# Kernel optimization log

Measured on AMD Instinct MI355X. Metric: run time of the kernel, lower is better.

The kernel has to match this reference:

```python
"""Hybrid retention / HGRN2 diffusion backbone: one inference step that serves
(i) a context-encoding pass and (ii) a denoising pass with the same weights.

Inputs:
  x_prompt   (BATCH, SEQ, D_MODEL)          context tokens of BATCH new requests
  x_sample   (DEC_BATCH, DEC_SEQ, D_MODEL)  noisy latent tokens, flattened grid of GRID_W columns
  state_ret  (DEC_BATCH, DEPTH, 2, RET_HEADS, RET_DK, RET_DV)  cached final context retention states [fwd, bwd]
  state_hgrn (DEC_BATCH, DEPTH, 2, HG_HEADS, HG_DK, HG_DV)     cached final context HGRN2 states [fwd, bwd]
  c          (DEC_BATCH, D_MODEL)  conditioning vectors of the denoising requests
  c_ctx      (D_MODEL,)            learned constant modulation vector of context tokens
  followed by the layer weights (leading dim DEPTH).
Output tuple:
  (y_prompt       (BATCH, SEQ, D_MODEL),
   y_sample       (DEC_BATCH, DEC_SEQ, D_MODEL),
   new_state_ret  (BATCH, DEPTH, 2, RET_HEADS, RET_DK, RET_DV),
   new_state_hgrn (BATCH, DEPTH, 2, HG_HEADS, HG_DK, HG_DV))
"""
import jax, jax.numpy as jnp
from jax import lax
import numpy as np

D_MODEL = 1024
BATCH = 16
SEQ = 256
DEPTH = 1
DEC_BATCH = 4
DEC_SEQ = 2048

GRID_W = 64
RET_HEADS = 4
RET_DK = 128
RET_DV = 256
RET_CHUNK = 128
HG_HEADS = 8
HG_DK = 128
HG_DV = 128
HG_CHUNK = 32
D_FF = 2816
N_MOD = 9
ROPE_BASE = 10000.0
EPS = 1e-6
RET_QK = RET_HEADS * RET_DK
RET_V = RET_HEADS * RET_DV
HG_KW = HG_HEADS * HG_DK
HG_VW = HG_HEADS * HG_DV
SPLITS = (RET_QK, RET_QK, RET_V, RET_V, HG_KW, HG_KW, HG_KW, HG_VW, HG_VW, D_MODEL, D_MODEL)
IN_WIDTH = sum(SPLITS)


def rms_norm(x, w):
    xf = x.astype(jnp.float32)
    y = xf * lax.rsqrt(jnp.mean(xf * xf, axis=-1, keepdims=True) + EPS)
    return (y * w.astype(jnp.float32)).astype(x.dtype)


def head_rms(x):
    return x * lax.rsqrt(jnp.mean(x * x, axis=-1, keepdims=True) + EPS)


def modulate(x, shift, scale):
    return x * (1.0 + scale) + shift


def swiglu(h, w13, w2):
    a, b = jnp.split(h @ w13, 2, axis=-1)
    return (jax.nn.silu(a) * b) @ w2


def rope_2d(x, n_tokens):
    rows = n_tokens // GRID_W
    r, cl = jnp.meshgrid(jnp.arange(rows), jnp.arange(GRID_W), indexing='ij')
    r = r.reshape(-1).astype(jnp.float32)
    cl = cl.reshape(-1).astype(jnp.float32)
    half = x.shape[-1] // 2
    quarter = half // 2
    inv_freq = ROPE_BASE ** (-jnp.arange(quarter, dtype=jnp.float32) / quarter)

    def rot(xh, pos):
        ang = pos[:, None] * inv_freq[None, :]
        cos = jnp.cos(ang)[None, :, None, :]
        sin = jnp.sin(ang)[None, :, None, :]
        x1, x2 = jnp.split(xh, 2, axis=-1)
        return jnp.concatenate([x1 * cos - x2 * sin, x2 * cos + x1 * sin], axis=-1)

    return jnp.concatenate([rot(x[..., :half], r), rot(x[..., half:], cl)], axis=-1)


def to_chunks(x, chunk):
    b, n = x.shape[:2]
    return x.reshape(b, n // chunk, chunk, *x.shape[2:]).swapaxes(0, 1)


def from_chunks(y):
    n, b, chunk = y.shape[:3]
    return y.swapaxes(0, 1).reshape(b, n * chunk, *y.shape[3:])


def retention_scan(q, k, v, log_g, s0):
    '''Chunkwise retention, one direction. q,k (B,L,H,Dk), v (B,L,H,Dv), log_g (H,), s0 (B,H,Dk,Dv).'''
    C = RET_CHUNK
    idx = jnp.arange(C, dtype=jnp.float32)
    diff = idx[:, None] - idx[None, :]
    causal = diff >= 0
    dmat = jnp.where(causal[None], jnp.exp(jnp.where(causal, diff, 0.0)[None] * log_g[:, None, None]), 0.0)
    q_dec = jnp.exp((idx + 1.0)[:, None] * log_g[None, :])
    k_dec = jnp.exp((C - 1.0 - idx)[:, None] * log_g[None, :])
    c_dec = jnp.exp(C * log_g)

    def step(s, inp):
        qc, kc, vc = inp
        scores = jnp.einsum('bihd,bjhd->bhij', qc, kc) * dmat[None]
        o = (jnp.einsum('bhij,bjhe->bihe', scores, vc)
             + jnp.einsum('bihd,bhde->bihe', qc * q_dec[None, :, :, None], s))
        s = c_dec[None, :, None, None] * s + jnp.einsum('bjhd,bjhe->bhde', kc * k_dec[None, :, :, None], vc)
        return s, o

    s_fin, o = lax.scan(step, s0, (to_chunks(q, C), to_chunks(k, C), to_chunks(v, C)))
    return from_chunks(o), s_fin


def gla_scan(q, k, v, log_f, s0):
    '''Chunkwise HGRN2 recurrence S_t = diag(f_t) S_{t-1} + k_t v_t^T, o_t = S_t^T q_t.
    q,k,log_f (B,L,H,K), v (B,L,H,V), s0 (B,H,K,V).'''
    C = HG_CHUNK
    tri = jnp.tril(jnp.ones((C, C), dtype=bool))[None, :, :, None, None]

    def step(s, inp):
        qc, kc, vc, gc = inp
        b = jnp.cumsum(gc, axis=1)
        diff = b[:, :, None] - b[:, None, :]
        dec = jnp.where(tri, jnp.exp(jnp.where(tri, diff, 0.0)), 0.0)
        a = jnp.einsum('bthk,bshk,btshk->bhts', qc, kc, dec)
        o = jnp.einsum('bhts,bshv->bthv', a, vc) + jnp.einsum('bthk,bhkv->bthv', qc * jnp.exp(b), s)
        b_last = b[:, -1]
        s = (jnp.exp(b_last)[..., None] * s
             + jnp.einsum('bshk,bshv->bhkv', kc * jnp.exp(b_last[:, None] - b), vc))
        return s, o

    s_fin, o = lax.scan(step, s0, (to_chunks(q, C), to_chunks(k, C), to_chunks(v, C), to_chunks(log_f, C)))
    return from_chunks(o), s_fin


def flip(t):
    return jnp.flip(t, axis=1)


def mixer(h, s0_ret, s0_hg, use_rope, lp):
    '''Parallel retention and HGRN2 branches on the same input h (B,L,D).'''
    f32 = jnp.float32
    B, L, _ = h.shape
    proj = h @ lp['w_in']
    cuts = np.cumsum(SPLITS)[:-1].tolist()
    rq, rk, rv, rg, hq, hff, hfb, hi, hog, gr, gh = jnp.split(proj, cuts, axis=-1)

    rq = rq.reshape(B, L, RET_HEADS, RET_DK).astype(f32)
    rk = rk.reshape(B, L, RET_HEADS, RET_DK).astype(f32)
    rv = rv.reshape(B, L, RET_HEADS, RET_DV).astype(f32)
    if use_rope:
        rq = rope_2d(rq, L)
        rk = rope_2d(rk, L)
    rk = rk * (RET_DK ** -0.5)
    log_gam = jax.nn.log_sigmoid(lp['ret_decay'].astype(f32))
    of, sf = retention_scan(rq, rk, rv, log_gam[0], s0_ret[:, 0])
    ob, sb = retention_scan(flip(rq), flip(rk), flip(rv), log_gam[1], s0_ret[:, 1])
    o_ret = head_rms(of + flip(ob)).reshape(B, L, RET_V) * jax.nn.silu(rg.astype(f32))
    y_ret = o_ret.astype(h.dtype) @ lp['w_ret_proj']

    q = jax.nn.silu(hq.reshape(B, L, HG_HEADS, HG_DK).astype(f32)) * (HG_DK ** -0.5)
    iv = hi.reshape(B, L, HG_HEADS, HG_DV).astype(f32)
    lb = lp['lb'].reshape(2, HG_HEADS, HG_DK)
    f_f = lb[0] + (1.0 - lb[0]) * jax.nn.sigmoid(hff.reshape(B, L, HG_HEADS, HG_DK).astype(f32))
    f_b = lb[1] + (1.0 - lb[1]) * jax.nn.sigmoid(hfb.reshape(B, L, HG_HEADS, HG_DK).astype(f32))
    of2, sf2 = gla_scan(q, 1.0 - f_f, iv, jnp.log(f_f), s0_hg[:, 0])
    ob2, sb2 = gla_scan(flip(q), flip(1.0 - f_b), flip(iv), flip(jnp.log(f_b)), s0_hg[:, 1])
    o_hg = head_rms(of2 + flip(ob2)) * lp['hg_norm_w'].astype(f32).reshape(HG_HEADS, HG_DV)
    o_hg = o_hg.reshape(B, L, HG_VW) * jax.nn.silu(hog.astype(f32))
    y_hg = o_hg.astype(h.dtype) @ lp['w_hg_proj']

    merged = jax.nn.sigmoid(gr) * y_ret + jax.nn.sigmoid(gh) * y_hg
    out = merged @ lp['w_o']
    return out, jnp.stack([sf, sb], axis=1), jnp.stack([sf2, sb2], axis=1)


def trunk_layer(x, mod, s0_ret, s0_hg, use_rope, lp):
    sh1, sc1, g1, sh2, sc2, g2, sh3, sc3, g3 = jnp.split(mod, N_MOD, axis=-1)
    nw = lp['norm_w']
    x = x + 0.5 * g1 * swiglu(modulate(rms_norm(x, nw[0]), sh1, sc1), lp['ffn1_w13'], lp['ffn1_w2'])
    mix, s_ret, s_hg = mixer(modulate(rms_norm(x, nw[1]), sh2, sc2), s0_ret, s0_hg, use_rope, lp)
    x = x + g2 * mix
    x = x + 0.5 * g3 * swiglu(modulate(rms_norm(x, nw[2]), sh3, sc3), lp['ffn2_w13'], lp['ffn2_w2'])
    return x, s_ret, s_hg


def setup_inputs(seed: int = 0) -> dict:
    key = jax.random.key(seed)
    ks = jax.random.split(key, 24)
    f32 = jnp.float32

    def nrm(k, shape, scale):
        return jax.random.normal(k, shape, f32) * scale

    ret_base = jnp.asarray(np.log(2.0 ** (5.0 + np.arange(RET_HEADS)) - 1.0), f32)
    return {
        'x_prompt': nrm(ks[0], (BATCH, SEQ, D_MODEL), 1.0),
        'x_sample': nrm(ks[1], (DEC_BATCH, DEC_SEQ, D_MODEL), 1.0),
        'state_ret': nrm(ks[2], (DEC_BATCH, DEPTH, 2, RET_HEADS, RET_DK, RET_DV), 0.5),
        'state_hgrn': nrm(ks[3], (DEC_BATCH, DEPTH, 2, HG_HEADS, HG_DK, HG_DV), 0.5),
        'c': nrm(ks[4], (DEC_BATCH, D_MODEL), 1.0),
        'c_ctx': nrm(ks[5], (D_MODEL,), 1.0),
        'ada_w': nrm(ks[6], (DEPTH, D_MODEL, N_MOD * D_MODEL), 0.5 * D_MODEL ** -0.5),
        'ada_b': nrm(ks[7], (DEPTH, N_MOD * D_MODEL), 0.01),
        'norm_w': 1.0 + nrm(ks[8], (DEPTH, 3, D_MODEL), 0.01),
        'ffn1_w13': nrm(ks[9], (DEPTH, D_MODEL, 2 * D_FF), D_MODEL ** -0.5),
        'ffn1_w2': nrm(ks[10], (DEPTH, D_FF, D_MODEL), D_FF ** -0.5),
        'ffn2_w13': nrm(ks[11], (DEPTH, D_MODEL, 2 * D_FF), D_MODEL ** -0.5),
        'ffn2_w2': nrm(ks[12], (DEPTH, D_FF, D_MODEL), D_FF ** -0.5),
        'w_in': nrm(ks[13], (DEPTH, D_MODEL, IN_WIDTH), D_MODEL ** -0.5),
        'ret_decay': ret_base[None, None, :] + nrm(ks[14], (DEPTH, 2, RET_HEADS), 0.1),
        'hg_lb_logits': nrm(ks[15], (2, DEPTH + 1, HG_KW), 0.1),
        'hg_norm_w': 1.0 + nrm(ks[16], (DEPTH, HG_VW), 0.01),
        'w_ret_proj': nrm(ks[17], (DEPTH, RET_V, D_MODEL), RET_V ** -0.5),
        'w_hg_proj': nrm(ks[18], (DEPTH, HG_VW, D_MODEL), HG_VW ** -0.5),
        'w_o': nrm(ks[19], (DEPTH, D_MODEL, D_MODEL), D_MODEL ** -0.5),
        'final_norm_w': 1.0 + nrm(ks[20], (D_MODEL,), 0.01),
    }


def reference(x_prompt, x_sample, state_ret, state_hgrn, c, c_ctx, ada_w, ada_b, norm_w,
              ffn1_w13, ffn1_w2, ffn2_w13, ffn2_w2, w_in, ret_decay, hg_lb_logits, hg_norm_w,
              w_ret_proj, w_hg_proj, w_o, final_norm_w):
    f32 = jnp.float32
    lb_all = jnp.cumsum(jax.nn.softmax(hg_lb_logits.astype(f32), axis=1), axis=1)
    bp = x_prompt.shape[0]
    zero_ret = jnp.zeros((bp, 2, RET_HEADS, RET_DK, RET_DV), f32)
    zero_hg = jnp.zeros((bp, 2, HG_HEADS, HG_DK, HG_DV), f32)
    xp, xs = x_prompt, x_sample
    new_ret, new_hg = [], []
    for l in range(DEPTH):
        lp = {
            'norm_w': norm_w[l], 'ffn1_w13': ffn1_w13[l], 'ffn1_w2': ffn1_w2[l],
            'ffn2_w13': ffn2_w13[l], 'ffn2_w2': ffn2_w2[l], 'w_in': w_in[l],
            'ret_decay': ret_decay[l], 'lb': lb_all[:, l], 'hg_norm_w': hg_norm_w[l],
            'w_ret_proj': w_ret_proj[l], 'w_hg_proj': w_hg_proj[l], 'w_o': w_o[l],
        }
        mod_ctx = (jax.nn.silu(c_ctx) @ ada_w[l] + ada_b[l])[None, None, :]
        mod_lat = (jax.nn.silu(c) @ ada_w[l] + ada_b[l])[:, None, :]
        xp, s_ret, s_hg = trunk_layer(xp, mod_ctx, zero_ret, zero_hg, False, lp)
        new_ret.append(s_ret)
        new_hg.append(s_hg)
        xs, _, _ = trunk_layer(xs, mod_lat, state_ret[:, l].astype(f32), state_hgrn[:, l].astype(f32), True, lp)
    y_prompt = rms_norm(xp, final_norm_w)
    y_sample = rms_norm(xs, final_norm_w)
    new_state_ret = jnp.stack(new_ret, axis=1).astype(x_prompt.dtype)
    new_state_hgrn = jnp.stack(new_hg, axis=1).astype(x_prompt.dtype)
    return (y_prompt, y_sample, new_state_ret, new_state_hgrn)
```

## Files before the change

### kernel.hip

```cpp
#include <hip/hip_runtime.h>
#include <hip/hip_cooperative_groups.h>
#include <cstdint>
#include <cstdio>
namespace cg = cooperative_groups;

#define DEVI __device__ __forceinline__
#define LAS __attribute__((address_space(3)))
#define GAS __attribute__((address_space(1)))

constexpr int D = 1024, MP = 4096, MS = 8192, MT = 12288, FF = 2816, NPROJ = 8192, NMOD = 9 * 1024;
constexpr int PASS_ROWS = 4096;
constexpr float EPS = 1e-6f;
constexpr int C_RQ = 0, C_RK = 512, C_RV = 1024, C_RG = 2048, C_HQ = 3072, C_GF = 4096, C_GB = 5120, C_HI = 6144, C_HOG = 7168;
constexpr int W_GR = 8192, WIN_N = 10240;
constexpr float QK_SCALE = 0.08838834764831845f;

constexpr size_t MiB = 1u << 20;
constexpr size_t WS_MOD = 0;
constexpr size_t WS_LB = 192 * 1024;
constexpr size_t WS_ROPE = 200 * 1024;
constexpr size_t WS_W13A = 1 * MiB, WS_W2A = 12 * MiB, WS_W13B = 18 * MiB, WS_W2B = 29 * MiB;
constexpr size_t WS_WIN = 35 * MiB, WS_WG = 51 * MiB, WS_WR = 55 * MiB, WS_WH = 57 * MiB, WS_WO = 59 * MiB;
constexpr size_t WS_H = 61 * MiB;
constexpr size_t WS_ORET = 85 * MiB, WS_OHG = 109 * MiB;
constexpr size_t WS_PROJ = 133 * MiB;
constexpr size_t WS_ST = 199 * MiB;

typedef unsigned short bf16_t;
typedef float f32x4 __attribute__((ext_vector_type(4)));
typedef float f32x2 __attribute__((ext_vector_type(2)));
typedef unsigned u32x4 __attribute__((ext_vector_type(4)));
typedef unsigned u32x2 __attribute__((ext_vector_type(2)));
typedef short bf16x8 __attribute__((ext_vector_type(8)));

struct P {
    const float* in[21];
    float* out;
    unsigned char* ws;
    int lo, hi;
};

DEVI float bf2f(bf16_t v) { return __uint_as_float(((unsigned)v) << 16); }
DEVI unsigned f2bf(float f) { unsigned u = __float_as_uint(f); return (u + 0x7fffu + ((u >> 16) & 1u)) >> 16; }
typedef __bf16 bf16x2_t __attribute__((ext_vector_type(2)));
DEVI unsigned pk2(float lo, float hi) { bf16x2_t v; v[0] = (__bf16)lo; v[1] = (__bf16)hi; return __builtin_bit_cast(unsigned, v); }
DEVI float bflo(unsigned w) { return __uint_as_float(w << 16); }
DEVI float bfhi(unsigned w) { return __uint_as_float(w & 0xffff0000u); }
DEVI float sigmoidf_(float x) { return 1.0f / (1.0f + __expf(-x)); }
DEVI float siluf_(float x) { return x / (1.0f + __expf(-x)); }
DEVI int mod_row(int m) { return m < MP ? 0 : 1 + ((m - MP) >> 11); }

typedef LAS unsigned char* ldsp;
#define HYBRID 0
namespace pg8 {
#define PG8_LAS __attribute__((address_space(3)))
typedef unsigned short bf16_t;
typedef short bf16x8 __attribute__((ext_vector_type(8)));
typedef float f32x4 __attribute__((ext_vector_type(4)));
typedef unsigned u32x4 __attribute__((ext_vector_type(4)));
constexpr int BM = 256, BK = 64, HALF = 128, HTB = HALF * BK * 2  , STAGE_BYTES = 8 * HTB, NXCD = 8, WGM = 8;

__host__ __device__ __forceinline__ int lds_byte(int r, int c) { const int st = (r >> 4) * 2 + (c >> 5), rr = r & 15, cc = c & 31, ob = rr * 64 + cc * 2; return st * 1024 + (ob ^ (((ob >> 9) & 1) << 5)); }
__host__ __device__ __forceinline__ void stage_rc(int b, int& R, int& C) { const int st = b / 1024, sb = b % 1024, swz = sb ^ (((sb >> 9) & 1) << 5); R = (st >> 1) * 16 + swz / 64; C = (st & 1) * 32 + (swz % 64) / 2; }
__host__ __device__ __forceinline__ int perm32(int rho) { const int n = rho >> 4, i = rho & 15; return 8 * (i >> 2) + 4 * n + (i & 3); }

struct Unit { int pm, pn; };
struct Gemm { const bf16_t* A; const bf16_t* Bt; int M, N, K; };

struct StaticOrder {
    int nM, nN, nwg, G, c;
    __host__ __device__ void init(int M, int N, int G_, int c_) { nM = M / BM; nN = N / BM; nwg = nM * nN; G = G_; c = c_; }
    __host__ __device__ bool next(int i, Unit& u) const {
        const long L = (long)i * G + c; if (L >= nwg) return false;
        int wgid = (int)L; { const int q = nwg / NXCD, r = nwg % NXCD, xcd = wgid % NXCD, off = wgid / NXCD; wgid = (xcd < r ? xcd * (q + 1) : r * (q + 1) + (xcd - r) * q) + off; }
        const int nig = WGM * nN, gid = wgid / nig, fm = gid * WGM, gsz = (nM - fm) < WGM ? (nM - fm) : WGM;
        u.pm = fm + ((wgid % nig) % gsz); u.pn = (wgid % nig) / gsz; return true;
    }
    __device__ __forceinline__ void a_ready(const Unit&) const {}
    __device__ __forceinline__ void done(const Unit&) const {}
};


struct EpiSwiglu {
    static constexpr bool PERM = true, AFTER_DRAIN = false, HAS_MID = false;
    bf16_t* act;
    __device__ __forceinline__ void mid(f32x4 (&)[2][2][4][2], const Unit&, int, int, int, int) const {}
    __device__ __forceinline__ void operator()(const f32x4 (&acc)[2][2][4][2], const Unit& u, int wr, int wc, int fr, int fq) const {
        const int row0 = u.pm * BM + wr * 64 + fr, col0 = u.pn * 128 + wc * 32 + 8 * fq;
#pragma unroll
        for (int ai = 0; ai < 2; ++ai)
#pragma unroll
            for (int m = 0; m < 4; ++m) {
                float v[8];
#pragma unroll
                for (int n = 0; n < 2; ++n)
#pragma unroll
                    for (int e = 0; e < 4; ++e) { const float a = acc[ai][0][m][n][e], b = acc[ai][1][m][n][e]; v[n * 4 + e] = a / (1.0f + __expf(-a)) * b; }
                u32x4 w; w.x = ::pk2(v[0], v[1]); w.y = ::pk2(v[2], v[3]); w.z = ::pk2(v[4], v[5]); w.w = ::pk2(v[6], v[7]);
                *(u32x4*)(act + (size_t)(row0 + ai * HALF + m * 16) * 2816 + col0) = w;
            }
    }
};
struct EpiResid {
    static constexpr bool PERM = false, AFTER_DRAIN = false, HAS_MID = false;
    const float* xp; const float* xs; float* out; const float* mod; int gidx; float scale;
    __device__ __forceinline__ void mid(f32x4 (&)[2][2][4][2], const Unit&, int, int, int, int) const {}
    __device__ __forceinline__ void operator()(const f32x4 (&acc)[2][2][4][2], const Unit& u, int wr, int wc, int fr, int fq) const {
        const int rowt = u.pm * BM, row0 = rowt + wr * 64 + fr, col0 = u.pn * BM + wc * 32 + 4 * fq;
        const float* gate = mod + (size_t)(rowt < 4096 ? 0 : 1 + ((rowt - 4096) >> 11)) * 9216 + gidx * 1024;
        const float* xb = rowt < 4096 ? xp : xs - (size_t)4096 * 1024;
#pragma unroll
        for (int bj = 0; bj < 2; ++bj)
#pragma unroll
            for (int n = 0; n < 2; ++n) {
                const int c = col0 + bj * HALF + n * 16;
                const f32x4 g4 = *(const f32x4*)(gate + c) * scale;
#pragma unroll
                for (int ai = 0; ai < 2; ++ai)
#pragma unroll
                    for (int m = 0; m < 4; ++m) { const size_t off = (size_t)(row0 + ai * HALF + m * 16) * 1024 + c;
                        const f32x4 xin = *(const f32x4*)(xb + off); *(f32x4*)(out + off) = xin + g4 * acc[ai][bj][m][n]; }
            }
    }
};
struct EpiWin {
    static constexpr bool PERM = true, AFTER_DRAIN = false, HAS_MID = false;
    bf16_t* PR; const float* lb; const float* rope; int pass;
    __device__ __forceinline__ void mid(f32x4 (&)[2][2][4][2], const Unit&, int, int, int, int) const {}
    __device__ __forceinline__ void operator()(const f32x4 (&acc)[2][2][4][2], const Unit& u, int wr, int wc, int fr, int fq) const {
        const int row0 = u.pm * BM + wr * 64 + fr;
        if (u.pn < 4) {
            const int hh = wc >> 1, part = wc & 1, i0 = 8 * fq;
            const float sc = u.pn >= 2 ? 0.08838834764831845f : 1.0f;
#pragma unroll
            for (int ai = 0; ai < 2; ++ai)
#pragma unroll
                for (int m = 0; m < 4; ++m) {
                    const int row = row0 + ai * HALF + m * 16;
                    float cs[8], sn[8];
                    if (pass > 0) { const int t = row & 2047; const int pos = part ? (t & 63) : (t >> 6);
                        const f32x4* rp = (const f32x4*)(rope + (size_t)(pos * 32 + i0) * 2);
#pragma unroll
                        for (int q = 0; q < 4; ++q) { const f32x4 r4 = rp[q]; cs[2 * q] = r4[0]; sn[2 * q] = r4[1]; cs[2 * q + 1] = r4[2]; sn[2 * q + 1] = r4[3]; } }
                    else {
#pragma unroll
                        for (int q = 0; q < 8; ++q) { cs[q] = 1.0f; sn[q] = 0.0f; } }
                    float y1[8], y2[8];
#pragma unroll
                    for (int e = 0; e < 8; ++e) { const float x1 = acc[ai][0][m][e >> 2][e & 3], x2 = acc[ai][1][m][e >> 2][e & 3];
                        y1[e] = (x1 * cs[e] - x2 * sn[e]) * sc; y2[e] = (x2 * cs[e] + x1 * sn[e]) * sc; }
                    bf16_t* dst = PR + (size_t)row * 8192 + u.pn * BM + 128 * hh + 64 * part + i0;
                    u32x4 w; w.x = ::pk2(y1[0], y1[1]); w.y = ::pk2(y1[2], y1[3]); w.z = ::pk2(y1[4], y1[5]); w.w = ::pk2(y1[6], y1[7]);
                    *(u32x4*)dst = w;
                    w.x = ::pk2(y2[0], y2[1]); w.y = ::pk2(y2[2], y2[3]); w.z = ::pk2(y2[4], y2[5]); w.w = ::pk2(y2[6], y2[7]);
                    *(u32x4*)(dst + 32) = w;
                }
        } else {
            const int seg = u.pn >> 2;
#pragma unroll
            for (int bj = 0; bj < 2; ++bj) {
                const int col = u.pn * BM + bj * HALF + wc * 32 + 8 * fq;
                float l[8];
                if (seg == 4 || seg == 5) {
                    const f32x4 l0 = *(const f32x4*)(lb + (col - 4096)), l1 = *(const f32x4*)(lb + (col - 4096) + 4);
#pragma unroll
                    for (int e = 0; e < 4; ++e) { l[e] = l0[e]; l[4 + e] = l1[e]; }
                } else {
#pragma unroll
                    for (int e = 0; e < 8; ++e) l[e] = 0.f;
                }
#pragma unroll
                for (int ai = 0; ai < 2; ++ai)
#pragma unroll
                    for (int m = 0; m < 4; ++m) {
                        float v[8];
#pragma unroll
                        for (int e = 0; e < 8; ++e) { float x = acc[ai][bj][m][e >> 2][e & 3];
                            if (seg == 2 || seg == 7) x = x / (1.0f + __expf(-x));
                            else if (seg == 3) x = x / (1.0f + __expf(-x)) * 0.08838834764831845f;
                            else if (seg == 4 || seg == 5) x = __logf(l[e] + (1.0f - l[e]) / (1.0f + __expf(-x)));
                            v[e] = x; }
                        u32x4 w; w.x = ::pk2(v[0], v[1]); w.y = ::pk2(v[2], v[3]); w.z = ::pk2(v[4], v[5]); w.w = ::pk2(v[6], v[7]);
                        *(u32x4*)(PR + (size_t)(row0 + ai * HALF + m * 16) * 8192 + col) = w;
                    }
            }
        }
    }
};
struct EpiGates {
    static constexpr bool PERM = true, AFTER_DRAIN = false, HAS_MID = false;
    bf16_t* G;
    __device__ __forceinline__ void mid(f32x4 (&)[2][2][4][2], const Unit&, int, int, int, int) const {}
    __device__ __forceinline__ void operator()(const f32x4 (&acc)[2][2][4][2], const Unit& u, int wr, int wc, int fr, int fq) const {
        const int row0 = u.pm * BM + wr * 64 + fr;
#pragma unroll
        for (int bj = 0; bj < 2; ++bj) {
            const int col = u.pn * BM + bj * HALF + wc * 32 + 8 * fq;
#pragma unroll
            for (int ai = 0; ai < 2; ++ai)
#pragma unroll
                for (int m = 0; m < 4; ++m) {
                    float v[8];
#pragma unroll
                    for (int e = 0; e < 8; ++e) v[e] = 1.0f / (1.0f + __expf(-acc[ai][bj][m][e >> 2][e & 3]));
                    u32x4 w; w.x = ::pk2(v[0], v[1]); w.y = ::pk2(v[2], v[3]); w.z = ::pk2(v[4], v[5]); w.w = ::pk2(v[6], v[7]);
                    *(u32x4*)(G + (size_t)(row0 + ai * HALF + m * 16) * 2048 + col) = w;
                }
        }
    }
};
struct EpiMergeA {
    static constexpr bool PERM = false, AFTER_DRAIN = false, HAS_MID = false;
    const bf16_t* G; float* T;
    __device__ __forceinline__ void mid(f32x4 (&)[2][2][4][2], const Unit&, int, int, int, int) const {}
    __device__ __forceinline__ void operator()(const f32x4 (&acc)[2][2][4][2], const Unit& u, int wr, int wc, int fr, int fq) const {
        const int row0 = u.pm * BM + wr * 64 + fr, col0 = u.pn * BM + wc * 32 + 4 * fq;
#pragma unroll
        for (int ai = 0; ai < 2; ++ai)
#pragma unroll
            for (int m = 0; m < 4; ++m) { const size_t row = (size_t)(row0 + ai * HALF + m * 16);
#pragma unroll
                for (int bj = 0; bj < 2; ++bj)
#pragma unroll
                    for (int n = 0; n < 2; ++n) { const int c = col0 + bj * HALF + n * 16;
                        const u32x2 g = *(const u32x2*)(G + row * 2048 + c);
                        f32x4 v = acc[ai][bj][m][n]; v[0] *= ::bflo(g.x); v[1] *= ::bfhi(g.x); v[2] *= ::bflo(g.y); v[3] *= ::bfhi(g.y);
                        *(f32x4*)(T + row * 1024 + c) = v; } }
    }
};
struct EpiMergeB {
    static constexpr bool PERM = false, AFTER_DRAIN = false, HAS_MID = false;
    const bf16_t* G; const float* T; bf16_t* Mg;
    __device__ __forceinline__ void mid(f32x4 (&)[2][2][4][2], const Unit&, int, int, int, int) const {}
    __device__ __forceinline__ void operator()(const f32x4 (&acc)[2][2][4][2], const Unit& u, int wr, int wc, int fr, int fq) const {
        const int row0 = u.pm * BM + wr * 64 + fr, col0 = u.pn * BM + wc * 32 + 4 * fq;
#pragma unroll
        for (int ai = 0; ai < 2; ++ai)
#pragma unroll
            for (int m = 0; m < 4; ++m) { const size_t row = (size_t)(row0 + ai * HALF + m * 16);
#pragma unroll
                for (int bj = 0; bj < 2; ++bj)
#pragma unroll
                    for (int n = 0; n < 2; ++n) { const int c = col0 + bj * HALF + n * 16;
                        const u32x2 g = *(const u32x2*)(G + row * 2048 + 1024 + c);
                        f32x4 v = acc[ai][bj][m][n]; const f32x4 t = *(const f32x4*)(T + row * 1024 + c);
                        v[0] = v[0] * ::bflo(g.x) + t[0]; v[1] = v[1] * ::bfhi(g.x) + t[1]; v[2] = v[2] * ::bflo(g.y) + t[2]; v[3] = v[3] * ::bfhi(g.y) + t[3];
                        u32x2 w; w.x = ::pk2(v[0], v[1]); w.y = ::pk2(v[2], v[3]);
                        *(u32x2*)(Mg + row * 1024 + c) = w; } }
    }
};

template <class Epi, class Sched, bool ALIGN_EPI = false, bool SP2 = false>
__device__ __forceinline__ void gemm_phase(PG8_LAS unsigned char* lds, const Gemm g, const Sched& S, const Epi& E) {
    int tid_ = threadIdx.x; asm volatile("" : "+v"(tid_)); const int tid = tid_, wid = __builtin_amdgcn_readfirstlane(tid >> 6), lane = tid & 63, wr = wid >> 2, wc = wid & 3, fr = lane & 15, fq = lane >> 4;
    const int K = g.K, nt = K / BK;
    unsigned voffA[2], voffB[2];
#pragma unroll
    for (int i = 0; i < 2; ++i) { int R, C; stage_rc(tid * 16 + i * 8192, R, C); const int Rb = Epi::PERM ? ((R & ~31) + perm32(R & 31)) : R;
        voffA[i] = (unsigned)(R * K + C) * 2u; voffB[i] = (unsigned)(Rb * K + C) * 2u; }
    const size_t kstep = (size_t)(BK * 2);
    const size_t hstep = (size_t)HALF * K * 2;
    const size_t tstep = 2 * hstep;
    const unsigned ldsw = (unsigned)wid * 1024u;
    const int aoff = lds_byte(wr * 64 + fr, fq * 8), boff = lds_byte(wc * 32 + fr, fq * 8);
#define PG8_SA(b, h) (((b) * 2 + (h)) * HTB)
#define PG8_SB(b, h) ((4 + (b) * 2 + (h)) * HTB)
#define PG8_STAGE(bufoff, gbase, voff) do { _Pragma("unroll") for (int _i = 0; _i < 2; ++_i) \
        __builtin_amdgcn_global_load_lds((const unsigned*)((const char*)(gbase) + (voff)[_i]), (PG8_LAS unsigned*)(lds + (bufoff) + ldsw + _i * 8192), 16, 0, 0); } while (0)
#define PG8_LDA(dst, b, h) do { _Pragma("unroll") for (int m = 0; m < 4; ++m) _Pragma("unroll") for (int k = 0; k < 2; ++k) dst[m][k] = *(const PG8_LAS bf16x8*)(lds + PG8_SA(b, h) + aoff + m * 2048 + k * 1024); } while (0)
#define PG8_LDB(dst, b, h) do { _Pragma("unroll") for (int n = 0; n < 2; ++n) _Pragma("unroll") for (int k = 0; k < 2; ++k) dst[n][k] = *(const PG8_LAS bf16x8*)(lds + PG8_SB(b, h) + boff + n * 2048 + k * 1024); } while (0)
#define PG8_MMA(ai, bj, At, Bt) do { __builtin_amdgcn_s_setprio(1); _Pragma("unroll") for (int m = 0; m < 4; ++m) _Pragma("unroll") for (int n = 0; n < 2; ++n) _Pragma("unroll") for (int k = 0; k < 2; ++k) \
        acc[ai][bj][m][n] = __builtin_amdgcn_mfma_f32_16x16x32_bf16(Bt[n][k], At[m][k], acc[ai][bj][m][n], 0, 0, 0); __builtin_amdgcn_s_setprio(0); } while (0)
#define PG8_WAIT_V(n) asm volatile("s_waitcnt vmcnt(" #n ")" ::: "memory")
#define PG8_WAIT_L(n) asm volatile("s_waitcnt lgkmcnt(" #n ")" ::: "memory")
#define PG8_BAR __builtin_amdgcn_s_barrier()
#define PG8_SCHED __builtin_amdgcn_sched_barrier(0)
    Unit cur, nxt; int ui = 0;
    if (!S.next(0, cur)) return;
    f32x4 acc[2][2][4][2];
#pragma unroll
    for (int a = 0; a < 2; ++a)
#pragma unroll
        for (int b = 0; b < 2; ++b)
#pragma unroll
            for (int m = 0; m < 4; ++m)
#pragma unroll
                for (int n = 0; n < 2; ++n) acc[a][b][m][n] = (f32x4){0.f, 0.f, 0.f, 0.f};
    bf16x8 At[4][2], B0[2][2], B1[2][2];
    const char* cA = (const char*)g.A + (size_t)cur.pm * tstep; const char* cB = (const char*)g.Bt + (size_t)cur.pn * tstep;
    S.a_ready(cur);
    if constexpr (SP2) {
        PG8_STAGE(PG8_SB(0, 0), cB, voffB); PG8_STAGE(PG8_SB(0, 1), cB + hstep, voffB); PG8_STAGE(PG8_SA(0, 0), cA, voffA); PG8_STAGE(PG8_SA(0, 1), cA + hstep, voffA);
        if (wr == 1) PG8_BAR;
        PG8_WAIT_V(2); PG8_BAR;
        PG8_STAGE(PG8_SB(1, 0), cB + kstep, voffB); PG8_STAGE(PG8_SA(1, 0), cA + kstep, voffA); PG8_STAGE(PG8_SB(1, 1), cB + hstep + kstep, voffB);
        PG8_WAIT_V(6); PG8_BAR;
    } else {
        PG8_STAGE(PG8_SB(0, 0), cB, voffB); PG8_STAGE(PG8_SA(0, 0), cA, voffA); PG8_STAGE(PG8_SB(0, 1), cB + hstep, voffB); PG8_STAGE(PG8_SA(0, 1), cA + hstep, voffA);
        if (wr == 1) PG8_BAR;
        PG8_WAIT_V(4); PG8_BAR;
        PG8_STAGE(PG8_SB(1, 0), cB + kstep, voffB); PG8_STAGE(PG8_SA(1, 0), cA + kstep, voffA); PG8_STAGE(PG8_SB(1, 1), cB + hstep + kstep, voffB);
        PG8_WAIT_V(6); PG8_BAR;
    }
    for (;;) {
        const bool has_next = S.next(ui + 1, nxt);
        const char* nA = has_next ? (const char*)g.A + (size_t)nxt.pm * tstep : cA; const char* nB = has_next ? (const char*)g.Bt + (size_t)nxt.pn * tstep : cB;
        for (int t = 0; t < nt; t += 2) {
            if constexpr (Epi::HAS_MID) { if (t == (nt >> 1)) E.mid(acc, cur, wr, wc, fr, fq); }
            const bool last = (t == nt - 2);
            const char* a1 = cA + (size_t)(t + 1) * kstep;
            const char* a2 = last ? nA : cA + (size_t)(t + 2) * kstep; const char* b2 = last ? nB : cB + (size_t)(t + 2) * kstep;
            const char* a3 = a2 + kstep; const char* b3 = b2 + kstep;
            if (last && has_next) S.a_ready(nxt);
            if constexpr (SP2) {
            PG8_LDB(B0, 0, 0); PG8_LDB(B1, 0, 1); PG8_SCHED; PG8_LDA(At, 0, 0); PG8_STAGE(PG8_SA(1, 1), a1 + hstep, voffA);
            PG8_WAIT_V(8); PG8_WAIT_L(0); PG8_BAR; PG8_MMA(0, 0, At, B0); PG8_MMA(0, 1, At, B1); PG8_BAR; PG8_SCHED;
            PG8_LDA(At, 0, 1); PG8_STAGE(PG8_SB(0, 0), b2, voffB); PG8_STAGE(PG8_SB(0, 1), b2 + hstep, voffB); PG8_STAGE(PG8_SA(0, 0), a2, voffA);
            PG8_WAIT_V(8); PG8_WAIT_L(0); PG8_BAR; PG8_MMA(1, 0, At, B0); PG8_MMA(1, 1, At, B1); PG8_BAR; PG8_SCHED;
            PG8_LDB(B0, 1, 0); PG8_LDB(B1, 1, 1); PG8_SCHED; PG8_LDA(At, 1, 0); PG8_STAGE(PG8_SA(0, 1), a2 + hstep, voffA);
            PG8_WAIT_V(8); PG8_WAIT_L(0); PG8_BAR; PG8_MMA(0, 0, At, B0); PG8_MMA(0, 1, At, B1); PG8_BAR; PG8_SCHED;
            PG8_LDA(At, 1, 1); PG8_STAGE(PG8_SB(1, 0), b3, voffB); PG8_STAGE(PG8_SB(1, 1), b3 + hstep, voffB); PG8_STAGE(PG8_SA(1, 0), a3, voffA);
            PG8_WAIT_V(8); PG8_WAIT_L(0); PG8_BAR; PG8_MMA(1, 0, At, B0); PG8_MMA(1, 1, At, B1); PG8_BAR; PG8_SCHED;
            } else {
            PG8_LDB(B0, 0, 0); PG8_SCHED; PG8_LDA(At, 0, 0); PG8_STAGE(PG8_SA(1, 1), a1 + hstep, voffA);
            PG8_WAIT_L(8); PG8_BAR; PG8_WAIT_L(0); PG8_MMA(0, 0, At, B0); PG8_BAR; PG8_SCHED;
            PG8_LDB(B1, 0, 1); PG8_STAGE(PG8_SB(0, 0), b2, voffB);
            PG8_BAR; PG8_WAIT_L(0); PG8_MMA(0, 1, At, B1); PG8_BAR;
            PG8_LDA(At, 0, 1); PG8_STAGE(PG8_SA(0, 0), a2, voffA);
            PG8_BAR; PG8_WAIT_L(0); PG8_MMA(1, 0, At, B0); PG8_BAR; PG8_SCHED;
            PG8_STAGE(PG8_SB(0, 1), b2 + hstep, voffB);
            PG8_WAIT_V(6); PG8_BAR; PG8_MMA(1, 1, At, B1); PG8_BAR;
            PG8_LDB(B0, 1, 0); PG8_SCHED; PG8_LDA(At, 1, 0); PG8_STAGE(PG8_SA(0, 1), a2 + hstep, voffA);
            PG8_WAIT_L(8); PG8_BAR; PG8_WAIT_L(0); PG8_MMA(0, 0, At, B0); PG8_BAR; PG8_SCHED;
            PG8_LDB(B1, 1, 1); PG8_STAGE(PG8_SB(1, 0), b3, voffB);
            PG8_BAR; PG8_WAIT_L(0); PG8_MMA(0, 1, At, B1); PG8_BAR;
            PG8_LDA(At, 1, 1); PG8_STAGE(PG8_SA(1, 0), a3, voffA);
            PG8_BAR; PG8_WAIT_L(0); PG8_MMA(1, 0, At, B0); PG8_BAR; PG8_SCHED;
            PG8_STAGE(PG8_SB(1, 1), b3 + hstep, voffB);
            PG8_WAIT_V(6); PG8_BAR; PG8_MMA(1, 1, At, B1); PG8_BAR;
            }
        }
        if constexpr (ALIGN_EPI) { if (wr == 0) PG8_BAR; }
        if constexpr (!Epi::AFTER_DRAIN) { E(acc, cur, wr, wc, fr, fq); S.done(cur); }
        if (!has_next) break;
#pragma unroll
        for (int a = 0; a < 2; ++a)
#pragma unroll
            for (int b = 0; b < 2; ++b)
#pragma unroll
                for (int m = 0; m < 4; ++m)
#pragma unroll
                    for (int n = 0; n < 2; ++n) acc[a][b][m][n] = (f32x4){0.f, 0.f, 0.f, 0.f};
        cur = nxt; cA = nA; cB = nB; ++ui;
        if constexpr (ALIGN_EPI) { if (wr == 1) PG8_BAR; }
    }
    PG8_WAIT_V(0);
    if constexpr (!ALIGN_EPI) { if (wr == 0) PG8_BAR; }
    PG8_BAR;
    if constexpr (Epi::AFTER_DRAIN) { E.fused(acc, cur, wr, wc, fr, fq, lds, wid, lane); S.done(cur); }
#undef PG8_SA
#undef PG8_SB
#undef PG8_STAGE
#undef PG8_LDA
#undef PG8_LDB
#undef PG8_MMA
#undef PG8_WAIT_V
#undef PG8_WAIT_L
#undef PG8_BAR
#undef PG8_SCHED
}
}

typedef float f32x16 __attribute__((ext_vector_type(16)));
constexpr size_t WS_RST = WS_ST;
constexpr size_t WS_HST = WS_ST + 16 * MiB;
constexpr size_t WS_HD = WS_ST + 48 * MiB;
constexpr size_t OUT_RET = (size_t)MT * D, OUT_HG = OUT_RET + (size_t)16 * 2 * 4 * 128 * 256;

DEVI bf16x8 ldfrag(ldsp base, int stride, int row, int k0, int hh) { return *(const LAS bf16x8*)(base + row * stride + (k0 + 8 * hh) * 2); }
template <int NX> DEVI void mma_nx1(f32x16 (&acc)[NX], ldsp X, int xs, int x0, ldsp Y, int ys, int y0, int ksteps, int r, int hh) {
    for (int s = 0; s < ksteps; ++s) {
        const bf16x8 b = ldfrag(Y, ys, y0 + r, 16 * s, hh);
#pragma unroll
        for (int t = 0; t < NX; ++t) { const bf16x8 a = ldfrag(X, xs, x0 + 32 * t + r, 16 * s, hh); acc[t] = __builtin_amdgcn_mfma_f32_32x32x16_bf16(a, b, acc[t], 0, 0, 0); }
    }
}
template <int NX> DEVI void zero_acc(f32x16 (&acc)[NX]) {
#pragma unroll
    for (int t = 0; t < NX; ++t)
#pragma unroll
        for (int i = 0; i < 16; ++i) acc[t][i] = 0.f;
}
DEVI void stage_nat(ldsp dst, int ls, const bf16_t* src, size_t gstride, int rows, int lc, int tid) {
    const int n = rows << lc;
    for (int u = tid; u < n; u += 512) { const int rr = u >> lc, c = u & ((1 << lc) - 1);
        const u32x4 v = *(const u32x4*)(src + (size_t)rr * gstride + c * 8);
        *(LAS u32x4*)(dst + rr * ls + c * 16) = v; }
}
template <class F> DEVI void stage_tr(ldsp dst, int ls, const bf16_t* src, size_t gstride, int T, int ncol, int tid, F scale) {
    const int lane = tid & 63, wv = tid >> 6, nbj = T >> 5, nbc = ncol >> 5;
    for (int blk = wv; blk < nbj * nbc; blk += 8) {
        const int bj = blk % nbj, bc = blk / nbj, jp = bj * 16 + (lane & 15), cc = bc * 4 + (lane >> 4);
        const u32x4 v0 = *(const u32x4*)(src + (size_t)(2 * jp) * gstride + cc * 8), v1 = *(const u32x4*)(src + (size_t)(2 * jp + 1) * gstride + cc * 8);
        const float s0 = scale(2 * jp), s1 = scale(2 * jp + 1);
#pragma unroll
        for (int q = 0; q < 4; ++q) {
            *(LAS unsigned*)(dst + (cc * 8 + 2 * q) * ls + jp * 4) = pk2(bflo(v0[q]) * s0, bflo(v1[q]) * s1);
            *(LAS unsigned*)(dst + (cc * 8 + 2 * q + 1) * ls + jp * 4) = pk2(bfhi(v0[q]) * s0, bfhi(v1[q]) * s1);
        }
    }
}
DEVI float log2_gamma(const P& p, int dir, int h) { const float rd = p.in[14][dir * 4 + h]; return -log2f(1.0f + expf(-rd)); }
DEVI u32x2 pack4(const f32x16& a, int g) { u32x2 w; w.x = pk2(a[4 * g], a[4 * g + 1]); w.y = pk2(a[4 * g + 2], a[4 * g + 3]); return w; }

DEVI void ret_stage_a(const P& p, ldsp lds, int pass, int item, int tid) {
    const int cg = item >> 2, h = item & 3, lane = tid & 63, w = __builtin_amdgcn_readfirstlane(tid >> 6), r = lane & 31, hh = lane >> 5;
    const bf16_t* PR = (const bf16_t*)(p.ws + WS_PROJ) + (size_t)(cg * 128) * NPROJ;
    const float lgf = log2_gamma(p, 0, h), lgb = log2_gamma(p, 1, h);
    ldsp vT = lds, kfT = lds + 69632, kbT = lds + 104448;
    stage_tr(vT, 272, PR + C_RV + h * 256, NPROJ, 128, 256, tid, [](int) { return 1.0f; });
    stage_tr(kfT, 272, PR + C_RK + h * 128, NPROJ, 128, 128, tid, [lgf](int j) { return exp2f(lgf * (float)(127 - j)); });
    stage_tr(kbT, 272, PR + C_RK + h * 128, NPROJ, 128, 128, tid, [lgb](int j) { return exp2f(lgb * (float)j); });
    __syncthreads();
#pragma unroll 1
    for (int dir = 0; dir < 2; ++dir) {
        f32x16 acc[4]; zero_acc(acc);
        mma_nx1<4>(acc, dir ? kbT : kfT, 272, 0, vT, 272, 32 * w, 8, r, hh);
        bf16_t* ST = (bf16_t*)(p.ws + WS_RST) + ((size_t)(cg * 4 + h) * 2 + dir) * 32768 + (size_t)(32 * w + r) * 128;
#pragma unroll
        for (int t = 0; t < 4; ++t)
#pragma unroll
            for (int g = 0; g < 4; ++g) *(u32x2*)(ST + 32 * t + 8 * g + 4 * hh) = pack4(acc[t], g);
    }
    __syncthreads();
}
DEVI void ret_stage_b(const P& p, int pass, int tid, int G) {
    const int nseq = pass == 0 ? 16 : 2, nc = pass == 0 ? 2 : 16;
    const int total = nseq * 8 * 4096;
    for (int idx = blockIdx.x * 512 + tid; idx < total; idx += G * 512) {
        const int dkg = idx & 15, e = (idx >> 4) & 255, hd = (idx >> 12) & 7, s = idx >> 15, dir = hd & 1, h = hd >> 1, dk0 = dkg * 8;
        const float cdec = exp2f(log2_gamma(p, dir, h) * 128.0f);
        float S[8];
        if (pass == 0) {
#pragma unroll
            for (int i = 0; i < 8; ++i) S[i] = 0.f;
        } else {
            const float* st = p.in[2] + ((size_t)(((pass - 1) * 2 + s) * 2 + dir) * 4 + h) * 32768;
#pragma unroll
            for (int i = 0; i < 8; ++i) S[i] = st[(dk0 + i) * 256 + e];
        }
        for (int cc = 0; cc < nc; ++cc) {
            const int c = dir ? nc - 1 - cc : cc;
            bf16_t* q = (bf16_t*)(p.ws + WS_RST) + ((size_t)((s * nc + c) * 4 + h) * 2 + dir) * 32768 + e * 128 + dk0;
            const u32x4 u = *(const u32x4*)q;
            u32x4 o; o.x = pk2(S[0], S[1]); o.y = pk2(S[2], S[3]); o.z = pk2(S[4], S[5]); o.w = pk2(S[6], S[7]);
            *(u32x4*)q = o;
#pragma unroll
            for (int qq = 0; qq < 4; ++qq) { S[2 * qq] = cdec * S[2 * qq] + bflo(u[qq]); S[2 * qq + 1] = cdec * S[2 * qq + 1] + bfhi(u[qq]); }
        }
        if (pass == 0) {
            float* ns = p.out + OUT_RET + ((size_t)(s * 2 + dir) * 4 + h) * 32768;
#pragma unroll
            for (int i = 0; i < 8; ++i) ns[(dk0 + i) * 256 + e] = S[i];
        }
    }
}
DEVI void ret_stage_c(const P& p, ldsp lds, int pass, int item, int tid) {
    const int cg = item >> 2, h = item & 3, lane = tid & 63, w = __builtin_amdgcn_readfirstlane(tid >> 6), r = lane & 31, hh = lane >> 5;
    const int nc = pass == 0 ? 2 : 16, c = cg % nc;
    const bf16_t* PR = (const bf16_t*)(p.ws + WS_PROJ) + (size_t)(cg * 128) * NPROJ;
    const float lgf = log2_gamma(p, 0, h), lgb = log2_gamma(p, 1, h);
    ldsp qL = lds, kP = lds + 34816, vS = lds + 69632; LAS float* red = (LAS float*)(lds + 139264);
    stage_nat(qL, 272, PR + C_RQ + h * 128, NPROJ, 128, 4, tid);
    stage_nat(kP, 272, PR + C_RK + h * 128, NPROJ, 128, 4, tid);
    stage_tr(vS, 272, PR + C_RV + h * 256, NPROJ, 128, 256, tid, [](int) { return 1.0f; });
    __syncthreads();
    const int ib = w & 3, wh = w >> 2, i = 32 * ib + r;
    {
        f32x16 ap[2]; zero_acc(ap);
        mma_nx1<2>(ap, kP, 272, 64 * wh, qL, 272, 32 * ib, 8, r, hh);
        __syncthreads();
#pragma unroll
        for (int t = 0; t < 2; ++t)
#pragma unroll
            for (int g = 0; g < 4; ++g) {
                float v[4];
#pragma unroll
                for (int e2 = 0; e2 < 4; ++e2) { const int j = 64 * wh + 32 * t + 8 * g + 4 * hh + e2, d = i - j;
                    const float wgt = d > 0 ? exp2f(lgf * (float)d) : (d < 0 ? exp2f(lgb * (float)(-d)) : 2.0f);
                    v[e2] = ap[t][4 * g + e2] * wgt; }
                u32x2 o; o.x = pk2(v[0], v[1]); o.y = pk2(v[2], v[3]);
                *(LAS u32x2*)(kP + i * 272 + (64 * wh + 32 * t + 8 * g + 4 * hh) * 2) = o;
            }
        __syncthreads();
    }
    f32x16 acc[4]; zero_acc(acc);
    mma_nx1<4>(acc, vS, 272, 128 * wh, kP, 272, 32 * ib, 8, r, hh);
    __syncthreads();
#pragma unroll 1
    for (int dir = 0; dir < 2; ++dir) {
        const bool has = pass != 0 || (dir == 0 ? c != 0 : c != nc - 1);
        if (has) {
            const bf16_t* ST = (const bf16_t*)(p.ws + WS_RST) + ((size_t)(cg * 4 + h) * 2 + dir) * 32768;
            stage_nat(vS, 272, ST, 128, 256, 4, tid);
            __syncthreads();
            f32x16 tmp[4]; zero_acc(tmp);
            mma_nx1<4>(tmp, vS, 272, 128 * wh, qL, 272, 32 * ib, 8, r, hh);
            const float sc = dir == 0 ? exp2f(lgf * (float)(i + 1)) : exp2f(lgb * (float)(128 - i));
#pragma unroll
            for (int t = 0; t < 4; ++t)
#pragma unroll
                for (int q = 0; q < 16; ++q) acc[t][q] += tmp[t][q] * sc;
            __syncthreads();
        }
    }
    float ss = 0.f;
#pragma unroll
    for (int t = 0; t < 4; ++t)
#pragma unroll
        for (int q = 0; q < 16; ++q) ss += acc[t][q] * acc[t][q];
    ss += __shfl_xor(ss, 32);
    if (hh == 0) red[wh * 128 + i] = ss;
    __syncthreads();
    const float rstd = rsqrtf((red[i] + red[128 + i]) * (1.0f / 256.0f) + EPS);
    const bf16_t* rg = PR + (size_t)i * NPROJ + C_RG + h * 256 + 128 * wh;
    bf16_t* O = (bf16_t*)(p.ws + WS_ORET) + (size_t)(pass * PASS_ROWS + cg * 128 + i) * 1024 + h * 256 + 128 * wh;
#pragma unroll
    for (int t = 0; t < 4; ++t)
#pragma unroll
        for (int g = 0; g < 4; ++g) { const int e = 32 * t + 8 * g + 4 * hh; const u32x2 gv = *(const u32x2*)(rg + e);
            u32x2 o; o.x = pk2(acc[t][4 * g] * rstd * bflo(gv.x), acc[t][4 * g + 1] * rstd * bfhi(gv.x)); o.y = pk2(acc[t][4 * g + 2] * rstd * bflo(gv.y), acc[t][4 * g + 3] * rstd * bfhi(gv.y));
            *(u32x2*)(O + e) = o; }
    __syncthreads();
}

DEVI void hg_stage_a(const P& p, ldsp lds, int pass, int item, int tid) {
    const int cg = item >> 3, h = item & 7, lane = tid & 63, w = __builtin_amdgcn_readfirstlane(tid >> 6), r = lane & 31, hh = lane >> 5;
    const bf16_t* PR = (const bf16_t*)(p.ws + WS_PROJ) + (size_t)(cg * 64) * NPROJ;
    ldsp graw = lds, vT = lds + 34816, kT = lds + 53248;
    stage_nat(graw, 272, PR + C_GF + h * 128, NPROJ, 64, 4, tid);
    stage_nat(graw + 17408, 272, PR + C_GB + h * 128, NPROJ, 64, 4, tid);
    stage_tr(vT, 144, PR + C_HI + h * 128, NPROJ, 64, 128, tid, [](int) { return 1.0f; });
    __syncthreads();
    if (tid < 256) {
        const int dir = tid >> 7, dk = tid & 127;
        const LAS bf16_t* g = (const LAS bf16_t*)(graw + dir * 17408) + dk;
        ldsp kd = kT + dir * 18432 + dk * 144;
        float run = 0.f;
        if (dir == 0) {
#pragma unroll 1
            for (int jg = 7; jg >= 0; --jg) {
                float v[8];
#pragma unroll
                for (int jj = 7; jj >= 0; --jj) { const float gv = bf2f(g[(8 * jg + jj) * 136]); v[jj] = (1.0f - __expf(gv)) * __expf(run); run += gv; }
                u32x4 o; o.x = pk2(v[0], v[1]); o.y = pk2(v[2], v[3]); o.z = pk2(v[4], v[5]); o.w = pk2(v[6], v[7]);
                *(LAS u32x4*)(kd + jg * 16) = o;
            }
        } else {
#pragma unroll 1
            for (int jg = 0; jg < 8; ++jg) {
                float v[8];
#pragma unroll
                for (int jj = 0; jj < 8; ++jj) { const float gv = bf2f(g[(8 * jg + jj) * 136]); v[jj] = (1.0f - __expf(gv)) * __expf(run); run += gv; }
                u32x4 o; o.x = pk2(v[0], v[1]); o.y = pk2(v[2], v[3]); o.z = pk2(v[4], v[5]); o.w = pk2(v[6], v[7]);
                *(LAS u32x4*)(kd + jg * 16) = o;
            }
        }
        ((float*)(p.ws + WS_HD))[((size_t)(cg * 8 + h) * 2 + dir) * 128 + dk] = __expf(run);
    }
    __syncthreads();
#pragma unroll 1
    for (int dir = 0; dir < 2; ++dir) {
        f32x16 acc[2]; zero_acc(acc);
        mma_nx1<2>(acc, kT + dir * 18432, 144, 64 * (w >> 2), vT, 144, 32 * (w & 3), 4, r, hh);
        bf16_t* ST = (bf16_t*)(p.ws + WS_HST) + ((size_t)(cg * 8 + h) * 2 + dir) * 16384 + (size_t)(32 * (w & 3) + r) * 128 + 64 * (w >> 2);
#pragma unroll
        for (int t = 0; t < 2; ++t)
#pragma unroll
            for (int g = 0; g < 4; ++g) *(u32x2*)(ST + 32 * t + 8 * g + 4 * hh) = pack4(acc[t], g);
    }
    __syncthreads();
}
DEVI void hg_stage_b(const P& p, int pass, int tid, int G) {
    const int nseq = pass == 0 ? 16 : 2, nc = pass == 0 ? 4 : 32;
    const int total = nseq * 16 * 2048;
    for (int idx = blockIdx.x * 512 + tid; idx < total; idx += G * 512) {
        const int dkg = idx & 15, e = (idx >> 4) & 127, hd = (idx >> 11) & 15, s = idx >> 15, dir = hd & 1, h = hd >> 1, dk0 = dkg * 8;
        float S[8];
        if (pass == 0) {
#pragma unroll
            for (int i = 0; i < 8; ++i) S[i] = 0.f;
        } else {
            const float* st = p.in[3] + ((size_t)(((pass - 1) * 2 + s) * 2 + dir) * 8 + h) * 16384;
#pragma unroll
            for (int i = 0; i < 8; ++i) S[i] = st[(dk0 + i) * 128 + e];
        }
        for (int cc = 0; cc < nc; ++cc) {
            const int c = dir ? nc - 1 - cc : cc;
            const size_t ci = (size_t)((s * nc + c) * 8 + h) * 2 + dir;
            bf16_t* q = (bf16_t*)(p.ws + WS_HST) + ci * 16384 + e * 128 + dk0;
            const float* dv = (const float*)(p.ws + WS_HD) + ci * 128 + dk0;
            const u32x4 u = *(const u32x4*)q; const f32x4 d0 = *(const f32x4*)dv, d1 = *(const f32x4*)(dv + 4);
            u32x4 o; o.x = pk2(S[0], S[1]); o.y = pk2(S[2], S[3]); o.z = pk2(S[4], S[5]); o.w = pk2(S[6], S[7]);
            *(u32x4*)q = o;
#pragma unroll
            for (int qq = 0; qq < 4; ++qq) { const float da = qq < 2 ? d0[2 * qq] : d1[2 * qq - 4], db = qq < 2 ? d0[2 * qq + 1] : d1[2 * qq - 3];
                S[2 * qq] = da * S[2 * qq] + bflo(u[qq]); S[2 * qq + 1] = db * S[2 * qq + 1] + bfhi(u[qq]); }
        }
        if (pass == 0) {
            float* ns = p.out + OUT_HG + ((size_t)(s * 2 + dir) * 8 + h) * 16384;
#pragma unroll
            for (int i = 0; i < 8; ++i) ns[(dk0 + i) * 128 + e] = S[i];
        }
    }
}
DEVI void hg_stage_c(const P& p, ldsp lds, int pass, int item, int tid) {
    const int cg = item >> 3, h = item & 7, lane = tid & 63, w = __builtin_amdgcn_readfirstlane(tid >> 6), r = lane & 31, hh = lane >> 5;
    const int nc = pass == 0 ? 4 : 32, c = cg % nc;
    const bool hasF = pass != 0 || c != 0, hasB = pass != 0 || c != nc - 1;
    const bf16_t* PR = (const bf16_t*)(p.ws + WS_PROJ) + (size_t)(cg * 64) * NPROJ;
    ldsp raw = lds, img = lds + 69632, vT = lds + 139264; LAS float* ref = (LAS float*)(lds + 157696); LAS float* red = (LAS float*)(lds + 158720);
    stage_nat(raw, 272, PR + C_GF + h * 128, NPROJ, 64, 4, tid);
    stage_nat(raw + 17408, 272, PR + C_GB + h * 128, NPROJ, 64, 4, tid);
    stage_nat(raw + 34816, 272, PR + C_HQ + h * 128, NPROJ, 64, 4, tid);
    stage_tr(vT, 144, PR + C_HI + h * 128, NPROJ, 64, 128, tid, [](int) { return 1.0f; });
    __syncthreads();
    if (tid < 256) {
        const int dir = tid >> 7, dk = tid & 127;
        const LAS bf16_t* g = (const LAS bf16_t*)(raw + dir * 17408) + dk;
        const LAS bf16_t* qr = (const LAS bf16_t*)(raw + 34816) + dk;
        LAS bf16_t* qi = (LAS bf16_t*)(img + dir * 34816) + dk; LAS bf16_t* ki = (LAS bf16_t*)(img + dir * 34816 + 17408) + dk;
        float d = 0.f;
#pragma unroll 4
        for (int t = 0; t < 32; ++t) { const int j = dir == 0 ? 31 - t : 32 + t; const float gv = bf2f(g[j * 136]);
            const float qv = bf2f(qr[j * 136]), kv = 1.0f - __expf(gv);
            qi[j * 136] = (bf16_t)f2bf(qv * __expf(d)); ki[j * 136] = (bf16_t)f2bf(kv * __expf(-d)); d -= gv; }
        ref[dir * 128 + dk] = __expf(-d);
        d = 0.f;
#pragma unroll 4
        for (int t = 0; t < 32; ++t) { const int j = dir == 0 ? 32 + t : 31 - t; const float gv = bf2f(g[j * 136]);
            d += gv;
            const float qv = bf2f(qr[j * 136]), kv = 1.0f - __expf(gv);
            qi[j * 136] = (bf16_t)f2bf(qv * __expf(d)); ki[j * 136] = (bf16_t)f2bf(kv * __expf(-d)); }
    }
    __syncthreads();
    ldsp qF = img, kF = img + 17408, qB = img + 34816, kB = img + 52224, Pm = kF;
    f32x16 af[1], ab[1];
    if (w < 4) {
        zero_acc(af); zero_acc(ab);
        mma_nx1<1>(af, kF, 272, 32 * (w >> 1), qF, 272, 32 * (w & 1), 8, r, hh);
        mma_nx1<1>(ab, kB, 272, 32 * (w >> 1), qB, 272, 32 * (w & 1), 8, r, hh);
    } else {
        const int t2 = tid - 256;
#pragma unroll 1
        for (int dir = 0; dir < 2; ++dir) {
            if (dir == 0 ? !hasF : !hasB) continue;
            const bf16_t* ST = (const bf16_t*)(p.ws + WS_HST) + ((size_t)(cg * 8 + h) * 2 + dir) * 16384;
            for (int u = t2; u < 2048; u += 256) { const int e = u >> 4, ch = u & 15;
                const u32x4 v = *(const u32x4*)(ST + e * 128 + ch * 8);
                const LAS float* rf = ref + dir * 128 + ch * 8;
                u32x4 o;
#pragma unroll
                for (int q = 0; q < 4; ++q) o[q] = pk2(bflo(v[q]) * rf[2 * q], bfhi(v[q]) * rf[2 * q + 1]);
                *(LAS u32x4*)(raw + dir * 34816 + e * 272 + ch * 16) = o; }
        }
    }
    __syncthreads();
    if (w < 4) {
        const int i = 32 * (w & 1) + r;
#pragma unroll
        for (int g = 0; g < 4; ++g) { float v[4];
#pragma unroll
            for (int e2 = 0; e2 < 4; ++e2) { const int j = 32 * (w >> 1) + 8 * g + 4 * hh + e2; v[e2] = (j <= i ? af[0][4 * g + e2] : 0.f) + (j >= i ? ab[0][4 * g + e2] : 0.f); }
            u32x2 o; o.x = pk2(v[0], v[1]); o.y = pk2(v[2], v[3]);
            *(LAS u32x2*)(Pm + i * 144 + (32 * (w >> 1) + 8 * g + 4 * hh) * 2) = o; }
    }
    __syncthreads();
    const int eb = w >> 1, ib = w & 1, i = 32 * ib + r;
    f32x16 acc[1]; zero_acc(acc);
    mma_nx1<1>(acc, vT, 144, 32 * eb, Pm, 144, 32 * ib, 4, r, hh);
    if (hasF) mma_nx1<1>(acc, raw, 272, 32 * eb, qF, 272, 32 * ib, 8, r, hh);
    if (hasB) mma_nx1<1>(acc, raw + 34816, 272, 32 * eb, qB, 272, 32 * ib, 8, r, hh);
    float ss = 0.f;
#pragma unroll
    for (int q = 0; q < 16; ++q) ss += acc[0][q] * acc[0][q];
    ss += __shfl_xor(ss, 32);
    if (hh == 0) red[eb * 64 + i] = ss;
    __syncthreads();
    const float rstd = rsqrtf((red[i] + red[64 + i] + red[128 + i] + red[192 + i]) * (1.0f / 128.0f) + EPS);
    const bf16_t* og = PR + (size_t)i * NPROJ + C_HOG + h * 128 + 32 * eb;
    const float* nw = p.in[16] + h * 128 + 32 * eb;
    bf16_t* O = (bf16_t*)(p.ws + WS_OHG) + (size_t)(pass * PASS_ROWS + cg * 64 + i) * 1024 + h * 128 + 32 * eb;
#pragma unroll
    for (int g = 0; g < 4; ++g) { const int e = 8 * g + 4 * hh; const u32x2 gv = *(const u32x2*)(og + e); const f32x4 n4 = *(const f32x4*)(nw + e);
        u32x2 o; o.x = pk2(acc[0][4 * g] * rstd * n4[0] * bflo(gv.x), acc[0][4 * g + 1] * rstd * n4[1] * bfhi(gv.x));
        o.y = pk2(acc[0][4 * g + 2] * rstd * n4[2] * bflo(gv.y), acc[0][4 * g + 3] * rstd * n4[3] * bfhi(gv.y));
        *(u32x2*)(O + e) = o; }
    __syncthreads();
}
DEVI int scan_nitems(int b, int G) { return G == 256 ? (b < 128 ? 2 : 3) : (640 - b + G - 1) / G; }
DEVI int scan_item(int b, int G, int k) { return G == 256 ? (b < 128 ? (k == 0 ? b : 128 + b) : 256 + (b - 128) * 3 + k) : b + k * G; }
#undef SCAN_A
#undef SCAN_B
#undef SCAN_C
#define SCAN_A { int tid = threadIdx.x; asm volatile("" : "+v"(tid)); const int n_ = scan_nitems(blockIdx.x, G); \
    for (int k_ = 0; k_ < n_; ++k_) { const int it_ = scan_item(blockIdx.x, G, k_); if (it_ < 128) ret_stage_a(p, lds, pass, it_, tid); else hg_stage_a(p, lds, pass, it_ - 128, tid); } }
#define SCAN_B { int tid = threadIdx.x; asm volatile("" : "+v"(tid)); ret_stage_b(p, pass, tid, G); hg_stage_b(p, pass, tid, G); }
#define SCAN_C { int tid = threadIdx.x; asm volatile("" : "+v"(tid)); const int n_ = scan_nitems(blockIdx.x, G); \
    for (int k_ = 0; k_ < n_; ++k_) { const int it_ = scan_item(blockIdx.x, G, k_); if (it_ < 128) ret_stage_c(p, lds, pass, it_, tid); else hg_stage_c(p, lds, pass, it_ - 128, tid); } }

constexpr int NWAVES = 8;
constexpr int LDS_BYTES = 163840;


DEVI float wave_sum(float v) {
#pragma unroll
    for (int o = 1; o < 64; o <<= 1) v += __shfl_xor(v, o);
    return v;
}

DEVI int map_row(int mode, int n) {
    if (mode == 1) { const int s = n >= 2816 ? 1 : 0, j = n - s * 2816; return 256 * (j >> 7) + 128 * s + (j & 127); }
    if (mode == 2) { if (n >= 1024) return n; const int t = n >> 8, q = n & 255, hh = q >> 7, part = (q >> 6) & 1, bj = (q >> 5) & 1, i = q & 31; return 256 * t + 128 * bj + 64 * hh + 32 * part + i; }
    return n;
}
DEVI void transpose_item(const float* __restrict__ W, int ldw, int n_base, bf16_t* __restrict__ WT, int Kdst, int koff, int mode, LAS float* scr, int item, int nblk, int lane) {
    const int kb = item / nblk, nb = item - kb * nblk, k0 = 64 * kb, n0 = 32 * nb;
#pragma unroll 8
    for (int i = 0; i < 32; ++i) { const int kk = 2 * i + (lane >> 5); scr[kk * 33 + (lane & 31)] = W[(size_t)(k0 + kk) * ldw + n_base + n0 + (lane & 31)]; }
    asm volatile("s_waitcnt lgkmcnt(0)" ::: "memory");
    const int c = lane & 7;
#pragma unroll
    for (int j = 0; j < 4; ++j) { const int n = (lane >> 3) + 8 * j; const LAS float* s = scr + (8 * c) * 33 + n;
        u32x4 o; o.x = pk2(s[0 * 33], s[1 * 33]); o.y = pk2(s[2 * 33], s[3 * 33]); o.z = pk2(s[4 * 33], s[5 * 33]); o.w = pk2(s[6 * 33], s[7 * 33]);
        *(u32x4*)(WT + (size_t)map_row(mode, n0 + n) * Kdst + koff + k0 + 8 * c) = o; }
    asm volatile("s_waitcnt lgkmcnt(0)" ::: "memory");
}
DEVI void phase_prologue(const P& p, ldsp lds, int tid, int lane, int wave, int G) {
    if ((int)blockIdx.x < 144) {
        LAS float* sc = (LAS float*)lds;
        LAS float* red = sc + 5 * 1024;
        for (int i = tid; i < 5 * 1024; i += 512) { const int r = i >> 10, k = i & 1023; const float v = r == 0 ? p.in[5][k] : p.in[4][(r - 1) * 1024 + k]; sc[i] = siluf_(v); }
        __syncthreads();
        const int col = blockIdx.x * 64 + lane;
        const float* W = p.in[6];
        float a0 = 0.f, a1 = 0.f, a2 = 0.f, a3 = 0.f, a4 = 0.f;
#pragma unroll 8
        for (int kk = 0; kk < 128; ++kk) { const int k = wave * 128 + kk; const float w = W[(size_t)k * NMOD + col];
            a0 += sc[k] * w; a1 += sc[1024 + k] * w; a2 += sc[2048 + k] * w; a3 += sc[3072 + k] * w; a4 += sc[4096 + k] * w; }
        red[(wave * 5 + 0) * 64 + lane] = a0; red[(wave * 5 + 1) * 64 + lane] = a1; red[(wave * 5 + 2) * 64 + lane] = a2; red[(wave * 5 + 3) * 64 + lane] = a3; red[(wave * 5 + 4) * 64 + lane] = a4;
        __syncthreads();
        if (tid < 320) { const int r = tid >> 6, l = tid & 63; float s = 0.f;
#pragma unroll
            for (int w = 0; w < 8; ++w) s += red[(w * 5 + r) * 64 + l];
            const int cc = blockIdx.x * 64 + l;
            ((float*)(p.ws + WS_MOD))[r * NMOD + cc] = s + p.in[7][cc]; }
        __syncthreads();
    }
    if ((int)blockIdx.x == G - 1) {
        for (int i = tid; i < 2048; i += 512) {
            const int d = i >> 10, k = i & 1023;
            const float l0 = p.in[15][(d * 2 + 0) * 1024 + k], l1 = p.in[15][(d * 2 + 1) * 1024 + k];
            ((float*)(p.ws + WS_LB))[i] = 1.0f / (1.0f + expf(l1 - l0));
            const int pos = i >> 5, fi = i & 31;
            const double inv = exp(-(double)fi / 32.0 * log(10000.0));
            const float angf = (float)pos * (float)inv;
            double a = (double)angf; const double twopi = 6.283185307179586476925;
            a -= twopi * rint(a / twopi);
            double s = 0.0, c = 0.0, a2 = a * a, tc = 1.0, ts = a;
            for (int n = 0; n < 14; ++n) { c += tc; s += ts; tc *= -a2 / ((2 * n + 1) * (2 * n + 2)); ts *= -a2 / ((2 * n + 2) * (2 * n + 3)); }
            float* rt = (float*)(p.ws + WS_ROPE); rt[i * 2] = (float)c; rt[i * 2 + 1] = (float)s;
        }
    }
    LAS float* scr = (LAS float*)(lds + 32768 + wave * 8704);
    const int gw = blockIdx.x * NWAVES + wave, NGW = G * NWAVES;
    constexpr int I13 = 16 * 176, I2 = 44 * 32, IWIN = 16 * 256, IWG = 16 * 64, ISQ = 16 * 32;
    constexpr int NITEMS = 2 * I13 + 2 * I2 + IWIN + IWG + 3 * ISQ;
    unsigned char* ws = p.ws;
    for (int it = gw; it < NITEMS; it += NGW) {
        int r = it;
        if (r < I13) { transpose_item(p.in[9], 5632, 0, (bf16_t*)(ws + WS_W13A), 1024, 0, 1, scr, r, 176, lane); continue; } r -= I13;
        if (r < I13) { transpose_item(p.in[11], 5632, 0, (bf16_t*)(ws + WS_W13B), 1024, 0, 1, scr, r, 176, lane); continue; } r -= I13;
        if (r < I2) { transpose_item(p.in[10], 1024, 0, (bf16_t*)(ws + WS_W2A), 2816, 0, 0, scr, r, 32, lane); continue; } r -= I2;
        if (r < I2) { transpose_item(p.in[12], 1024, 0, (bf16_t*)(ws + WS_W2B), 2816, 0, 0, scr, r, 32, lane); continue; } r -= I2;
        if (r < IWIN) { transpose_item(p.in[13], WIN_N, 0, (bf16_t*)(ws + WS_WIN), 1024, 0, 2, scr, r, 256, lane); continue; } r -= IWIN;
        if (r < IWG) { transpose_item(p.in[13], WIN_N, W_GR, (bf16_t*)(ws + WS_WG), 1024, 0, 0, scr, r, 64, lane); continue; } r -= IWG;
        if (r < ISQ) { transpose_item(p.in[17], 1024, 0, (bf16_t*)(ws + WS_WR), 1024, 0, 0, scr, r, 32, lane); continue; } r -= ISQ;
        if (r < ISQ) { transpose_item(p.in[18], 1024, 0, (bf16_t*)(ws + WS_WH), 1024, 0, 0, scr, r, 32, lane); continue; } r -= ISQ;
        transpose_item(p.in[19], 1024, 0, (bf16_t*)(ws + WS_WO), 1024, 0, 0, scr, r, 32, lane);
    }
}

DEVI void phase_modnorm(const P& p, int which, int lane, int wave, int G) {
    const int gw = blockIdx.x * NWAVES + wave, NGW = G * NWAVES;
    for (int m = gw; m < MT; m += NGW) {
        const float* xr = which == 0 ? (m < MP ? p.in[0] + (size_t)m * D : p.in[1] + (size_t)(m - MP) * D) : p.out + (size_t)m * D;
        f32x4 v[4]; float ss = 0.f;
#pragma unroll
        for (int j = 0; j < 4; ++j) { v[j] = *(const f32x4*)(xr + 4 * lane + 256 * j); ss += (v[j][0] * v[j][0] + v[j][1] * v[j][1]) + (v[j][2] * v[j][2] + v[j][3] * v[j][3]); }
        const float rstd = rsqrtf(wave_sum(ss) * (1.0f / D) + EPS);
        if (which == 3) {
            float* o = p.out + (size_t)m * D;
#pragma unroll
            for (int j = 0; j < 4; ++j) { const int c = 4 * lane + 256 * j; const f32x4 w = *(const f32x4*)(p.in[20] + c); *(f32x4*)(o + c) = v[j] * rstd * w; }
        } else {
            const float* nw = p.in[8] + which * D;
            const float* mod = (const float*)(p.ws + WS_MOD) + (size_t)mod_row(m) * NMOD;
            const float* sh = mod + (which * 3) * D; const float* sc = mod + (which * 3 + 1) * D;
            bf16_t* h = (bf16_t*)(p.ws + WS_H) + (size_t)m * D;
#pragma unroll
            for (int j = 0; j < 4; ++j) { const int c = 4 * lane + 256 * j;
                const f32x4 w = *(const f32x4*)(nw + c), s4 = *(const f32x4*)(sc + c), h4 = *(const f32x4*)(sh + c);
                const f32x4 y = v[j] * rstd * w * (s4 + 1.0f) + h4;
                u32x2 o; o.x = pk2(y[0], y[1]); o.y = pk2(y[2], y[3]); *(u32x2*)(h + c) = o; }
        }
    }
}

typedef GAS unsigned gu32;
#define RLX_AGENT __ATOMIC_RELAXED, __HIP_MEMORY_SCOPE_AGENT
constexpr size_t WS_BAR = 256 * 1024;
#define XB_TMO      128
#define XB_XCNT(j)  (256  + 64 * (j))
#define XB_XSUB(j)  (1280 + 64 * (j))
#define XB_XGEN(j)  (2304 + 64 * (j))
#define XB_TOP      3328
#define XB_TOPGEN   3392
#define XCD_BAR_WORDS 3456
#define XB_SPIN_CAP (1u << 18)

__device__ __forceinline__ unsigned xb_ld(unsigned* p)              { return __hip_atomic_load(p, __ATOMIC_RELAXED, __HIP_MEMORY_SCOPE_AGENT); }
__device__ __forceinline__ unsigned xb_add(unsigned* p, unsigned v) { return __hip_atomic_fetch_add(p, v, __ATOMIC_RELAXED, __HIP_MEMORY_SCOPE_AGENT); }
__device__ __forceinline__ unsigned xb_xcc_id() { return (unsigned)__builtin_amdgcn_s_getreg((3 << 11) | 20) & 0xFu; }
#define XB_SPIN(cond, bar) do { unsigned _sp = 0; while (cond) { __builtin_amdgcn_s_sleep(1); \
    if ((++_sp & 255u) == 0u) { if (xb_ld(&(bar)[XB_TMO])) break; if (_sp > XB_SPIN_CAP) { atomicAdd(&(bar)[XB_TMO], 1u); break; } } } } while (0)

struct XcdBarrier {
    unsigned* bar; unsigned x;
    volatile LAS unsigned* st;
};

__device__ __forceinline__ XcdBarrier xcd_barrier_post(unsigned* bar, volatile LAS unsigned* st) {
    XcdBarrier b; b.bar = bar; b.x = xb_xcc_id(); b.st = st;
    if (threadIdx.x == 0) (void)xb_add(&bar[XB_XCNT(b.x)], 1u);
    return b;
}
__device__ __forceinline__ void xcd_barrier_complete(unsigned* bar, unsigned x, unsigned& nloc, unsigned& nx) {
    const unsigned G = gridDim.x * gridDim.y * gridDim.z;
    unsigned sum, cnt, mine, sp = 0u;
    for (;;) {
        sum = 0u; cnt = 0u; mine = 0u;
#pragma unroll
        for (unsigned j = 0; j < 16; ++j) { const unsigned c = xb_ld(&bar[XB_XCNT(j)]); sum += c; cnt += (c > 0u) ? 1u : 0u; mine = (j == x) ? c : mine; }
        if (sum == G) break;
        __builtin_amdgcn_s_sleep(1);
        if ((++sp & 255u) == 0u) { if (xb_ld(&bar[XB_TMO])) break; if (sp > XB_SPIN_CAP) { atomicAdd(&bar[XB_TMO], 1u); break; } }
    }
    nloc = mine > 0u ? mine : 1u; nx = cnt > 0u ? cnt : 1u;
}

__device__ __forceinline__ void xcd_barrier(const XcdBarrier& b) {
    asm volatile("s_waitcnt vmcnt(0)" ::: "memory");
    __syncthreads();
    if (threadIdx.x == 0) {
        unsigned* bar = b.bar;
        __builtin_amdgcn_s_waitcnt(0);
        unsigned nloc = b.st[0], nx = b.st[1];
        if (nloc == 0u) { xcd_barrier_complete(bar, b.x, nloc, nx); b.st[0] = nloc; b.st[1] = nx; }
        const unsigned old = xb_add(&bar[XB_XSUB(b.x)], 1u);
        const unsigned gen = old / nloc;
        if (old + 1u == (gen + 1u) * nloc) {
            __builtin_amdgcn_fence(__ATOMIC_RELEASE, "agent");
            asm volatile("s_waitcnt vmcnt(0)" ::: "memory");
            const unsigned og = xb_add(&bar[XB_TOP], 1u);
            const unsigned tg = og / nx;
            if (og + 1u == (tg + 1u) * nx) xb_add(&bar[XB_TOPGEN], 1u);
            else XB_SPIN(xb_ld(&bar[XB_TOPGEN]) == tg, bar);
            __builtin_amdgcn_fence(__ATOMIC_ACQUIRE, "agent");
            xb_add(&bar[XB_XGEN(b.x)], 1u);
            asm volatile("s_waitcnt vmcnt(0)" ::: "memory");
        } else {
            XB_SPIN(xb_ld(&bar[XB_XGEN(b.x)]) == gen, bar);
            __builtin_amdgcn_fence(__ATOMIC_ACQUIRE, "agent");
            asm volatile("s_waitcnt vmcnt(0)" ::: "memory");
        }
    }
    __syncthreads();
}

#ifndef PHMASK
#define PHMASK 0xffff
#endif
#define PH(k) if (p.lo <= (k) && (k) < p.hi)
#define SYNC(k) do { if (p.lo <= (k) && (k) + 1 < p.hi) { if ((k) == 0) { asm volatile("s_waitcnt vmcnt(0) lgkmcnt(0)" ::: "memory"); cg::this_grid().sync(); } else xcd_barrier(bar); } } while (0)
#define GEMM_UP(WOFF) do { pg8::Gemm g{(const bf16_t*)(ws + WS_H), (const bf16_t*)(ws + (WOFF)), MT, 2 * FF, D}; \
    pg8::StaticOrder S; S.init(MT, 2 * FF, G, (int)blockIdx.x); pg8::EpiSwiglu E{(bf16_t*)(ws + WS_PROJ)}; \
    pg8::gemm_phase<pg8::EpiSwiglu, pg8::StaticOrder, true, true>(lds, g, S, E); } while (0)
#define GEMM_RES(AOFF, WOFF, KK, XP, XS, GIDX, SCL) do { pg8::Gemm g{(const bf16_t*)(ws + (AOFF)), (const bf16_t*)(ws + (WOFF)), MT, D, (KK)}; \
    pg8::StaticOrder S; S.init(MT, D, G, (int)blockIdx.x); pg8::EpiResid E{(XP), (XS), p.out, (const float*)(ws + WS_MOD), (GIDX), (SCL)}; \
    pg8::gemm_phase<pg8::EpiResid, pg8::StaticOrder, true, true>(lds, g, S, E); } while (0)

__global__ void __launch_bounds__(NWAVES * 64, 2) mk(P p) {
    extern __shared__ __attribute__((aligned(16))) unsigned char lds_raw[];
    ldsp lds = (ldsp)lds_raw;
    const int G = gridDim.x;
    unsigned char* ws = p.ws;
    volatile LAS unsigned* bst = (volatile LAS unsigned*)(lds + LDS_BYTES - 16);
    if (threadIdx.x < 2) bst[threadIdx.x] = 0u;
    __syncthreads();
    const XcdBarrier bar = xcd_barrier_post((unsigned*)(ws + WS_BAR), bst);
#define TIDS int tid = threadIdx.x; asm volatile("" : "+v"(tid)); const int lane = tid & 63, wave = __builtin_amdgcn_readfirstlane(tid >> 6); (void)lane; (void)wave;
    PH(0) { if (PHMASK & 1) { TIDS phase_prologue(p, lds, tid, lane, wave, G); } } SYNC(0);
    PH(1) { if (PHMASK & 2) { TIDS phase_modnorm(p, 0, lane, wave, G); } } SYNC(1);
    PH(2) { if (PHMASK & 4) GEMM_UP(WS_W13A); } SYNC(2);
    PH(3) { if (PHMASK & 8) GEMM_RES(WS_PROJ, WS_W2A, FF, p.in[0], p.in[1], 2, 0.5f); } SYNC(3);
    PH(4) { if (PHMASK & 2) { TIDS phase_modnorm(p, 1, lane, wave, G); } } SYNC(4);
    for (int pass = 0; pass < 3; ++pass) {
        const int b = 5 + 4 * pass;
        PH(b) { if (PHMASK & 16) {
            pg8::Gemm g{(const bf16_t*)(ws + WS_H) + (size_t)pass * PASS_ROWS * D, (const bf16_t*)(ws + WS_WIN), PASS_ROWS, NPROJ, D};
            pg8::StaticOrder S; S.init(PASS_ROWS, NPROJ, G, (int)blockIdx.x);
            pg8::EpiWin E{(bf16_t*)(ws + WS_PROJ), (const float*)(ws + WS_LB), (const float*)(ws + WS_ROPE), pass};
            pg8::gemm_phase<pg8::EpiWin, pg8::StaticOrder, true, true>(lds, g, S, E); } } SYNC(b);
        PH(b + 1) { SCAN_A } SYNC(b + 1);
        PH(b + 2) { SCAN_B } SYNC(b + 2);
        PH(b + 3) { SCAN_C } SYNC(b + 3);
    }
    PH(17) { if (PHMASK & 32) {
        pg8::Gemm g{(const bf16_t*)(ws + WS_H), (const bf16_t*)(ws + WS_WG), MT, 2048, D};
        pg8::StaticOrder S; S.init(MT, 2048, G, (int)blockIdx.x);
        pg8::EpiGates E{(bf16_t*)(ws + WS_PROJ)};
        pg8::gemm_phase<pg8::EpiGates, pg8::StaticOrder, true, true>(lds, g, S, E); } } SYNC(17);
    PH(18) { if (PHMASK & 64) {
        { pg8::Gemm g{(const bf16_t*)(ws + WS_ORET), (const bf16_t*)(ws + WS_WR), MT, D, D};
          pg8::StaticOrder S; S.init(MT, D, G, (int)blockIdx.x);
          pg8::EpiMergeA E{(const bf16_t*)(ws + WS_PROJ), (float*)(ws + WS_ST)};
          pg8::gemm_phase<pg8::EpiMergeA, pg8::StaticOrder, true, true>(lds, g, S, E); }
        { pg8::Gemm g{(const bf16_t*)(ws + WS_OHG), (const bf16_t*)(ws + WS_WH), MT, D, D};
          pg8::StaticOrder S; S.init(MT, D, G, (int)blockIdx.x);
          pg8::EpiMergeB E{(const bf16_t*)(ws + WS_PROJ), (const float*)(ws + WS_ST), (bf16_t*)(ws + WS_H)};
          pg8::gemm_phase<pg8::EpiMergeB, pg8::StaticOrder, true, true>(lds, g, S, E); } } } SYNC(18);
    PH(19) { if (PHMASK & 8) GEMM_RES(WS_H, WS_WO, D, p.out, p.out + (size_t)MP * D, 5, 1.0f); } SYNC(19);
    PH(20) { if (PHMASK & 2) { TIDS phase_modnorm(p, 2, lane, wave, G); } } SYNC(20);
    PH(21) { if (PHMASK & 4) GEMM_UP(WS_W13B); } SYNC(21);
    PH(22) { if (PHMASK & 8) GEMM_RES(WS_PROJ, WS_W2B, FF, p.out, p.out + (size_t)MP * D, 8, 0.5f); } SYNC(22);
    PH(23) { if (PHMASK & 2) { TIDS phase_modnorm(p, 3, lane, wave, G); } }
}

static int g_grid = 0;
static void launch_mk(const P& base, int lo, int hi, hipStream_t stream, bool coop) {
    P p = base; p.lo = lo; p.hi = hi;
    if (coop) { void* args[] = {&p}; hipError_t e = hipLaunchCooperativeKernel((void*)mk, dim3(g_grid), dim3(NWAVES * 64), args, LDS_BYTES, stream);
        if (e != hipSuccess) fprintf(stderr, "cooperative launch failed: %s (grid %d)\n", hipGetErrorString(e), g_grid); }
    else hipLaunchKernelGGL(mk, dim3(g_grid), dim3(NWAVES * 64), LDS_BYTES, stream, p);
}

extern "C" void kernel_launch(void* const* d_in, const int* in_sizes, int n_in, void* d_out, int out_size, void* d_ws, size_t ws_size, hipStream_t stream) {
    if (g_grid == 0) {
        int dev = 0, cus = 0, per_cu = 0;
        hipGetDevice(&dev);
        hipDeviceGetAttribute(&cus, hipDeviceAttributeMultiprocessorCount, dev);
        hipFuncSetAttribute((const void*)mk, hipFuncAttributeMaxDynamicSharedMemorySize, LDS_BYTES);
        hipOccupancyMaxActiveBlocksPerMultiprocessor(&per_cu, (const void*)mk, NWAVES * 64, LDS_BYTES);
        if (per_cu < 1) per_cu = 1;
        g_grid = cus * per_cu;
        (void)hipGetLastError();
    }
    P p{};
    for (int i = 0; i < 21; ++i) p.in[i] = (const float*)d_in[i];
    p.out = (float*)d_out; p.ws = (unsigned char*)d_ws;
#if HYBRID
    launch_mk(p, 0, 5, stream, true);
    for (int pass = 0; pass < 3; ++pass) {
        const int nseq = pass == 0 ? 16 : 2;
        launch_mk(p, 5 + 4 * pass, 9 + 4 * pass, stream, true);
#if HYBRID == 2 || HYBRID == 4
        k_ret_scan<<<nseq * 8, 256, 0, stream>>>(p, pass);
        k_ret_fin<<<PASS_ROWS * 4 / 4, 256, 0, stream>>>(p, pass);
#endif
#if HYBRID == 3 || HYBRID == 4
        k_hg_scan<<<nseq * 16, 128, 0, stream>>>(p, pass);
        k_hg_fin<<<PASS_ROWS * 8 / 4, 256, 0, stream>>>(p, pass);
#endif
    }
    launch_mk(p, 17, 24, stream, true);
#else
    (void)hipMemsetAsync((char*)d_ws + WS_BAR, 0, 16384, stream);
    launch_mk(p, 0, 24, stream, true);
#endif
}
```

Before: 1.521 ms.

## Defer weight transposes into idle GEMM blocks and batch scan staging loads

The prologue now converts only the first FFN up-projection weights. The remaining weight transposes run on blocks left idle during the up-projection and residual GEMM phases, so that work overlaps with matrix multiplies instead of sitting on the critical path. The LDS staging helpers are split into register-buffered load and store halves so that all global loads are issued before any LDS writes. The retention and HGRN chunk-state scans are merged into one grid-strided loop that batches several chunk loads per step, and ret_stage_c prefetches its state tiles. The cost is higher register pressure and a dependence on G==256 for the idle-block arithmetic.

```diff
diff --git a/kernel.hip b/kernel.hip
--- a/kernel.hip
+++ b/kernel.hip
@@ -379,6 +379,7 @@
 
 DEVI bf16x8 ldfrag(ldsp base, int stride, int row, int k0, int hh) { return *(const LAS bf16x8*)(base + row * stride + (k0 + 8 * hh) * 2); }
 template <int NX> DEVI void mma_nx1(f32x16 (&acc)[NX], ldsp X, int xs, int x0, ldsp Y, int ys, int y0, int ksteps, int r, int hh) {
+
     for (int s = 0; s < ksteps; ++s) {
         const bf16x8 b = ldfrag(Y, ys, y0 + r, 16 * s, hh);
 #pragma unroll
@@ -391,24 +392,32 @@
 #pragma unroll
         for (int i = 0; i < 16; ++i) acc[t][i] = 0.f;
 }
-DEVI void stage_nat(ldsp dst, int ls, const bf16_t* src, size_t gstride, int rows, int lc, int tid) {
-    const int n = rows << lc;
-    for (int u = tid; u < n; u += 512) { const int rr = u >> lc, c = u & ((1 << lc) - 1);
-        const u32x4 v = *(const u32x4*)(src + (size_t)rr * gstride + c * 8);
-        *(LAS u32x4*)(dst + rr * ls + c * 16) = v; }
-}
-template <class F> DEVI void stage_tr(ldsp dst, int ls, const bf16_t* src, size_t gstride, int T, int ncol, int tid, F scale) {
-    const int lane = tid & 63, wv = tid >> 6, nbj = T >> 5, nbc = ncol >> 5;
-    for (int blk = wv; blk < nbj * nbc; blk += 8) {
-        const int bj = blk % nbj, bc = blk / nbj, jp = bj * 16 + (lane & 15), cc = bc * 4 + (lane >> 4);
-        const u32x4 v0 = *(const u32x4*)(src + (size_t)(2 * jp) * gstride + cc * 8), v1 = *(const u32x4*)(src + (size_t)(2 * jp + 1) * gstride + cc * 8);
+template <int ROWS, int LC> struct NatBuf { u32x4 v[(ROWS << LC) / 512]; };
+template <int ROWS, int LC> DEVI void nat_load(NatBuf<ROWS, LC>& b, const bf16_t* src, size_t gstride, int tid) {
+#pragma unroll
+    for (int k = 0; k < (ROWS << LC) / 512; ++k) { const int u = tid + 512 * k, rr = u >> LC, c = u & ((1 << LC) - 1); b.v[k] = *(const u32x4*)(src + (size_t)rr * gstride + c * 8); }
+}
+template <int ROWS, int LC> DEVI void nat_store(const NatBuf<ROWS, LC>& b, ldsp dst, int ls, int tid) {
+#pragma unroll
+    for (int k = 0; k < (ROWS << LC) / 512; ++k) { const int u = tid + 512 * k, rr = u >> LC, c = u & ((1 << LC) - 1); *(LAS u32x4*)(dst + rr * ls + c * 16) = b.v[k]; }
+}
+template <int T, int NCOL> struct TrBuf { u32x4 v0[(T >> 5) * (NCOL >> 5) / 8], v1[(T >> 5) * (NCOL >> 5) / 8]; };
+template <int T, int NCOL> DEVI void tr_load(TrBuf<T, NCOL>& b, const bf16_t* src, size_t gstride, int tid) {
+    const int lane = tid & 63, wv = tid >> 6; constexpr int nbj = T >> 5;
+#pragma unroll
+    for (int k = 0; k < (T >> 5) * (NCOL >> 5) / 8; ++k) { const int blk = wv + 8 * k, bj = blk % nbj, bc = blk / nbj, jp = bj * 16 + (lane & 15), cc = bc * 4 + (lane >> 4);
+        b.v0[k] = *(const u32x4*)(src + (size_t)(2 * jp) * gstride + cc * 8); b.v1[k] = *(const u32x4*)(src + (size_t)(2 * jp + 1) * gstride + cc * 8); }
+}
+template <int T, int NCOL, class F> DEVI void tr_store(const TrBuf<T, NCOL>& b, ldsp dst, int ls, int tid, F scale) {
+    const int lane = tid & 63, wv = tid >> 6; constexpr int nbj = T >> 5;
+#pragma unroll
+    for (int k = 0; k < (T >> 5) * (NCOL >> 5) / 8; ++k) { const int blk = wv + 8 * k, bj = blk % nbj, bc = blk / nbj, jp = bj * 16 + (lane & 15), cc = bc * 4 + (lane >> 4);
         const float s0 = scale(2 * jp), s1 = scale(2 * jp + 1);
 #pragma unroll
         for (int q = 0; q < 4; ++q) {
-            *(LAS unsigned*)(dst + (cc * 8 + 2 * q) * ls + jp * 4) = pk2(bflo(v0[q]) * s0, bflo(v1[q]) * s1);
-            *(LAS unsigned*)(dst + (cc * 8 + 2 * q + 1) * ls + jp * 4) = pk2(bfhi(v0[q]) * s0, bfhi(v1[q]) * s1);
-        }
-    }
+            *(LAS unsigned*)(dst + (cc * 8 + 2 * q) * ls + jp * 4) = pk2(bflo(b.v0[k][q]) * s0, bflo(b.v1[k][q]) * s1);
+            *(LAS unsigned*)(dst + (cc * 8 + 2 * q + 1) * ls + jp * 4) = pk2(bfhi(b.v0[k][q]) * s0, bfhi(b.v1[k][q]) * s1);
+        } }
 }
 DEVI float log2_gamma(const P& p, int dir, int h) { const float rd = p.in[14][dir * 4 + h]; return -log2f(1.0f + expf(-rd)); }
 DEVI u32x2 pack4(const f32x16& a, int g) { u32x2 w; w.x = pk2(a[4 * g], a[4 * g + 1]); w.y = pk2(a[4 * g + 2], a[4 * g + 3]); return w; }
@@ -418,9 +427,11 @@
     const bf16_t* PR = (const bf16_t*)(p.ws + WS_PROJ) + (size_t)(cg * 128) * NPROJ;
     const float lgf = log2_gamma(p, 0, h), lgb = log2_gamma(p, 1, h);
     ldsp vT = lds, kfT = lds + 69632, kbT = lds + 104448;
-    stage_tr(vT, 272, PR + C_RV + h * 256, NPROJ, 128, 256, tid, [](int) { return 1.0f; });
-    stage_tr(kfT, 272, PR + C_RK + h * 128, NPROJ, 128, 128, tid, [lgf](int j) { return exp2f(lgf * (float)(127 - j)); });
-    stage_tr(kbT, 272, PR + C_RK + h * 128, NPROJ, 128, 128, tid, [lgb](int j) { return exp2f(lgb * (float)j); });
+    { TrBuf<128, 256> bv; TrBuf<128, 128> bk;
+      tr_load(bv, PR + C_RV + h * 256, NPROJ, tid); tr_load(bk, PR + C_RK + h * 128, NPROJ, tid);
+      tr_store(bv, vT, 272, tid, [](int) { return 1.0f; });
+      tr_store(bk, kfT, 272, tid, [lgf](int j) { return exp2f(lgf * (float)(127 - j)); });
+      tr_store(bk, kbT, 272, tid, [lgb](int j) { return exp2f(lgb * (float)j); }); }
     __syncthreads();
 #pragma unroll 1
     for (int dir = 0; dir < 2; ++dir) {
@@ -434,35 +445,79 @@
     }
     __syncthreads();
 }
-DEVI void ret_stage_b(const P& p, int pass, int tid, int G) {
-    const int nseq = pass == 0 ? 16 : 2, nc = pass == 0 ? 2 : 16;
-    const int total = nseq * 8 * 4096;
-    for (int idx = blockIdx.x * 512 + tid; idx < total; idx += G * 512) {
-        const int dkg = idx & 15, e = (idx >> 4) & 255, hd = (idx >> 12) & 7, s = idx >> 15, dir = hd & 1, h = hd >> 1, dk0 = dkg * 8;
-        const float cdec = exp2f(log2_gamma(p, dir, h) * 128.0f);
-        float S[8];
-        if (pass == 0) {
-#pragma unroll
-            for (int i = 0; i < 8; ++i) S[i] = 0.f;
-        } else {
-            const float* st = p.in[2] + ((size_t)(((pass - 1) * 2 + s) * 2 + dir) * 4 + h) * 32768;
-#pragma unroll
-            for (int i = 0; i < 8; ++i) S[i] = st[(dk0 + i) * 256 + e];
+template <int NB> DEVI void ret_b_item(const P& p, int pass, int idx, int nc) {
+    const int dkg = idx & 15, e = (idx >> 4) & 255, hd = (idx >> 12) & 7, s = idx >> 15, dir = hd & 1, h = hd >> 1, dk0 = dkg * 8;
+    const float cdec = exp2f(log2_gamma(p, dir, h) * 128.0f);
+    float S[8];
+    if (pass == 0) {
+#pragma unroll
+        for (int i = 0; i < 8; ++i) S[i] = 0.f;
+    } else {
+        const float* st = p.in[2] + ((size_t)(((pass - 1) * 2 + s) * 2 + dir) * 4 + h) * 32768;
+#pragma unroll
+        for (int i = 0; i < 8; ++i) S[i] = st[(dk0 + i) * 256 + e];
+    }
+    const long cstride = dir ? -(long)(4 * 2 * 32768) : (long)(4 * 2 * 32768);
+    bf16_t* q = (bf16_t*)(p.ws + WS_RST) + ((size_t)((s * nc + (dir ? nc - 1 : 0)) * 4 + h) * 2 + dir) * 32768 + e * 128 + dk0;
+    for (int c0 = 0; c0 < nc; c0 += NB) {
+        u32x4 u[NB];
+#pragma unroll
+        for (int k = 0; k < NB; ++k) u[k] = *(const u32x4*)(q + (long)k * cstride);
+#pragma unroll
+        for (int k = 0; k < NB; ++k) {
+            u32x4 o; o.x = pk2(S[0], S[1]); o.y = pk2(S[2], S[3]); o.z = pk2(S[4], S[5]); o.w = pk2(S[6], S[7]);
+            *(u32x4*)(q + (long)k * cstride) = o;
+#pragma unroll
+            for (int qq = 0; qq < 4; ++qq) { S[2 * qq] = cdec * S[2 * qq] + bflo(u[k][qq]); S[2 * qq + 1] = cdec * S[2 * qq + 1] + bfhi(u[k][qq]); }
         }
-        for (int cc = 0; cc < nc; ++cc) {
-            const int c = dir ? nc - 1 - cc : cc;
-            bf16_t* q = (bf16_t*)(p.ws + WS_RST) + ((size_t)((s * nc + c) * 4 + h) * 2 + dir) * 32768 + e * 128 + dk0;
-            const u32x4 u = *(const u32x4*)q;
+        q += (long)NB * cstride;
+    }
+    if (pass == 0) {
+        float* ns = p.out + OUT_RET + ((size_t)(s * 2 + dir) * 4 + h) * 32768;
+#pragma unroll
+        for (int i = 0; i < 8; ++i) ns[(dk0 + i) * 256 + e] = S[i];
+    }
+}
+template <int NB> DEVI void hg_b_item(const P& p, int pass, int idx, int nc) {
+    const int dkg = idx & 15, e = (idx >> 4) & 127, hd = (idx >> 11) & 15, s = idx >> 15, dir = hd & 1, h = hd >> 1, dk0 = dkg * 8;
+    float S[8];
+    if (pass == 0) {
+#pragma unroll
+        for (int i = 0; i < 8; ++i) S[i] = 0.f;
+    } else {
+        const float* st = p.in[3] + ((size_t)(((pass - 1) * 2 + s) * 2 + dir) * 8 + h) * 16384;
+#pragma unroll
+        for (int i = 0; i < 8; ++i) S[i] = st[(dk0 + i) * 128 + e];
+    }
+    const long cs = dir ? -16L : 16L;
+    size_t ci = (size_t)((s * nc + (dir ? nc - 1 : 0)) * 8 + h) * 2 + dir;
+    for (int c0 = 0; c0 < nc; c0 += NB) {
+        u32x4 u[NB]; f32x4 d0[NB], d1[NB];
+#pragma unroll
+        for (int k = 0; k < NB; ++k) { const size_t cik = ci + (long)k * cs;
+            u[k] = *(const u32x4*)((const bf16_t*)(p.ws + WS_HST) + cik * 16384 + e * 128 + dk0);
+            const float* dv = (const float*)(p.ws + WS_HD) + cik * 128 + dk0; d0[k] = *(const f32x4*)dv; d1[k] = *(const f32x4*)(dv + 4); }
+#pragma unroll
+        for (int k = 0; k < NB; ++k) { const size_t cik = ci + (long)k * cs;
             u32x4 o; o.x = pk2(S[0], S[1]); o.y = pk2(S[2], S[3]); o.z = pk2(S[4], S[5]); o.w = pk2(S[6], S[7]);
-            *(u32x4*)q = o;
-#pragma unroll
-            for (int qq = 0; qq < 4; ++qq) { S[2 * qq] = cdec * S[2 * qq] + bflo(u[qq]); S[2 * qq + 1] = cdec * S[2 * qq + 1] + bfhi(u[qq]); }
+            *(u32x4*)((bf16_t*)(p.ws + WS_HST) + cik * 16384 + e * 128 + dk0) = o;
+#pragma unroll
+            for (int qq = 0; qq < 4; ++qq) { const float da = qq < 2 ? d0[k][2 * qq] : d1[k][2 * qq - 4], db = qq < 2 ? d0[k][2 * qq + 1] : d1[k][2 * qq - 3];
+                S[2 * qq] = da * S[2 * qq] + bflo(u[k][qq]); S[2 * qq + 1] = db * S[2 * qq + 1] + bfhi(u[k][qq]); }
         }
-        if (pass == 0) {
-            float* ns = p.out + OUT_RET + ((size_t)(s * 2 + dir) * 4 + h) * 32768;
-#pragma unroll
-            for (int i = 0; i < 8; ++i) ns[(dk0 + i) * 256 + e] = S[i];
-        }
+        ci += (long)NB * cs;
+    }
+    if (pass == 0) {
+        float* ns = p.out + OUT_HG + ((size_t)(s * 2 + dir) * 8 + h) * 16384;
+#pragma unroll
+        for (int i = 0; i < 8; ++i) ns[(dk0 + i) * 128 + e] = S[i];
+    }
+}
+DEVI void scan_stage_b(const P& p, int pass, int tid, int G) {
+    const int nseq = pass == 0 ? 16 : 2, tot_r = nseq * 32768;
+    for (int idx = blockIdx.x * 512 + tid; idx < 2 * tot_r; idx += G * 512) {
+        if (idx < tot_r) { if (pass == 0) ret_b_item<2>(p, pass, idx, 2); else ret_b_item<8>(p, pass, idx, 16); }
+        else { if (pass == 0) hg_b_item<4>(p, pass, idx - tot_r, 4); else hg_b_item<4>(p, pass, idx - tot_r, 32); }
     }
 }
 DEVI void ret_stage_c(const P& p, ldsp lds, int pass, int item, int tid) {
@@ -471,9 +526,9 @@
     const bf16_t* PR = (const bf16_t*)(p.ws + WS_PROJ) + (size_t)(cg * 128) * NPROJ;
     const float lgf = log2_gamma(p, 0, h), lgb = log2_gamma(p, 1, h);
     ldsp qL = lds, kP = lds + 34816, vS = lds + 69632; LAS float* red = (LAS float*)(lds + 139264);
-    stage_nat(qL, 272, PR + C_RQ + h * 128, NPROJ, 128, 4, tid);
-    stage_nat(kP, 272, PR + C_RK + h * 128, NPROJ, 128, 4, tid);
-    stage_tr(vS, 272, PR + C_RV + h * 256, NPROJ, 128, 256, tid, [](int) { return 1.0f; });
+    { NatBuf<128, 4> bq, bk; TrBuf<128, 256> bv;
+      nat_load(bq, PR + C_RQ + h * 128, NPROJ, tid); nat_load(bk, PR + C_RK + h * 128, NPROJ, tid); tr_load(bv, PR + C_RV + h * 256, NPROJ, tid);
+      nat_store(bq, qL, 272, tid); nat_store(bk, kP, 272, tid); tr_store(bv, vS, 272, tid, [](int) { return 1.0f; }); }
     __syncthreads();
     const int ib = w & 3, wh = w >> 2, i = 32 * ib + r;
     {
@@ -494,25 +549,35 @@
             }
         __syncthreads();
     }
+    const bool has0 = pass != 0 || c != 0, has1 = pass != 0 || c != nc - 1;
+    const bf16_t* ST0 = (const bf16_t*)(p.ws + WS_RST) + ((size_t)(cg * 4 + h) * 2) * 32768;
+    NatBuf<256, 4> bs;
     f32x16 acc[4]; zero_acc(acc);
     mma_nx1<4>(acc, vS, 272, 128 * wh, kP, 272, 32 * ib, 8, r, hh);
     __syncthreads();
-#pragma unroll 1
-    for (int dir = 0; dir < 2; ++dir) {
-        const bool has = pass != 0 || (dir == 0 ? c != 0 : c != nc - 1);
-        if (has) {
-            const bf16_t* ST = (const bf16_t*)(p.ws + WS_RST) + ((size_t)(cg * 4 + h) * 2 + dir) * 32768;
-            stage_nat(vS, 272, ST, 128, 256, 4, tid);
-            __syncthreads();
-            f32x16 tmp[4]; zero_acc(tmp);
-            mma_nx1<4>(tmp, vS, 272, 128 * wh, qL, 272, 32 * ib, 8, r, hh);
-            const float sc = dir == 0 ? exp2f(lgf * (float)(i + 1)) : exp2f(lgb * (float)(128 - i));
-#pragma unroll
-            for (int t = 0; t < 4; ++t)
-#pragma unroll
-                for (int q = 0; q < 16; ++q) acc[t][q] += tmp[t][q] * sc;
-            __syncthreads();
-        }
+    if (has0 || has1) { nat_load(bs, has0 ? ST0 : ST0 + 32768, 128, tid); nat_store(bs, vS, 272, tid); }
+    __syncthreads();
+    if (has0 || has1) {
+        f32x16 tmp[4]; zero_acc(tmp);
+        mma_nx1<4>(tmp, vS, 272, 128 * wh, qL, 272, 32 * ib, 8, r, hh);
+        const float sc = has0 ? exp2f(lgf * (float)(i + 1)) : exp2f(lgb * (float)(128 - i));
+#pragma unroll
+        for (int t = 0; t < 4; ++t)
+#pragma unroll
+            for (int q = 0; q < 16; ++q) acc[t][q] += tmp[t][q] * sc;
+    }
+    if (has0 && has1) {
+        __syncthreads();
+        nat_load(bs, ST0 + 32768, 128, tid);
+        nat_store(bs, vS, 272, tid);
+        __syncthreads();
+        f32x16 tmp[4]; zero_acc(tmp);
+        mma_nx1<4>(tmp, vS, 272, 128 * wh, qL, 272, 32 * ib, 8, r, hh);
+        const float sc = exp2f(lgb * (float)(128 - i));
+#pragma unroll
+        for (int t = 0; t < 4; ++t)
+#pragma unroll
+            for (int q = 0; q < 16; ++q) acc[t][q] += tmp[t][q] * sc;
     }
     float ss = 0.f;
 #pragma unroll
@@ -538,9 +603,9 @@
     const int cg = item >> 3, h = item & 7, lane = tid & 63, w = __builtin_amdgcn_readfirstlane(tid >> 6), r = lane & 31, hh = lane >> 5;
     const bf16_t* PR = (const bf16_t*)(p.ws + WS_PROJ) + (size_t)(cg * 64) * NPROJ;
     ldsp graw = lds, vT = lds + 34816, kT = lds + 53248;
-    stage_nat(graw, 272, PR + C_GF + h * 128, NPROJ, 64, 4, tid);
-    stage_nat(graw + 17408, 272, PR + C_GB + h * 128, NPROJ, 64, 4, tid);
-    stage_tr(vT, 144, PR + C_HI + h * 128, NPROJ, 64, 128, tid, [](int) { return 1.0f; });
+    { NatBuf<64, 4> bf, bb; TrBuf<64, 128> bv;
+      nat_load(bf, PR + C_GF + h * 128, NPROJ, tid); nat_load(bb, PR + C_GB + h * 128, NPROJ, tid); tr_load(bv, PR + C_HI + h * 128, NPROJ, tid);
+      nat_store(bf, graw, 272, tid); nat_store(bb, graw + 17408, 272, tid); tr_store(bv, vT, 144, tid, [](int) { return 1.0f; }); }
     __syncthreads();
     if (tid < 256) {
         const int dir = tid >> 7, dk = tid & 127;
@@ -581,49 +646,15 @@
     }
     __syncthreads();
 }
-DEVI void hg_stage_b(const P& p, int pass, int tid, int G) {
-    const int nseq = pass == 0 ? 16 : 2, nc = pass == 0 ? 4 : 32;
-    const int total = nseq * 16 * 2048;
-    for (int idx = blockIdx.x * 512 + tid; idx < total; idx += G * 512) {
-        const int dkg = idx & 15, e = (idx >> 4) & 127, hd = (idx >> 11) & 15, s = idx >> 15, dir = hd & 1, h = hd >> 1, dk0 = dkg * 8;
-        float S[8];
-        if (pass == 0) {
-#pragma unroll
-            for (int i = 0; i < 8; ++i) S[i] = 0.f;
-        } else {
-            const float* st = p.in[3] + ((size_t)(((pass - 1) * 2 + s) * 2 + dir) * 8 + h) * 16384;
-#pragma unroll
-            for (int i = 0; i < 8; ++i) S[i] = st[(dk0 + i) * 128 + e];
-        }
-        for (int cc = 0; cc < nc; ++cc) {
-            const int c = dir ? nc - 1 - cc : cc;
-            const size_t ci = (size_t)((s * nc + c) * 8 + h) * 2 + dir;
-            bf16_t* q = (bf16_t*)(p.ws + WS_HST) + ci * 16384 + e * 128 + dk0;
-            const float* dv = (const float*)(p.ws + WS_HD) + ci * 128 + dk0;
-            const u32x4 u = *(const u32x4*)q; const f32x4 d0 = *(const f32x4*)dv, d1 = *(const f32x4*)(dv + 4);
-            u32x4 o; o.x = pk2(S[0], S[1]); o.y = pk2(S[2], S[3]); o.z = pk2(S[4], S[5]); o.w = pk2(S[6], S[7]);
-            *(u32x4*)q = o;
-#pragma unroll
-            for (int qq = 0; qq < 4; ++qq) { const float da = qq < 2 ? d0[2 * qq] : d1[2 * qq - 4], db = qq < 2 ? d0[2 * qq + 1] : d1[2 * qq - 3];
-                S[2 * qq] = da * S[2 * qq] + bflo(u[qq]); S[2 * qq + 1] = db * S[2 * qq + 1] + bfhi(u[qq]); }
-        }
-        if (pass == 0) {
-            float* ns = p.out + OUT_HG + ((size_t)(s * 2 + dir) * 8 + h) * 16384;
-#pragma unroll
-            for (int i = 0; i < 8; ++i) ns[(dk0 + i) * 128 + e] = S[i];
-        }
-    }
-}
 DEVI void hg_stage_c(const P& p, ldsp lds, int pass, int item, int tid) {
     const int cg = item >> 3, h = item & 7, lane = tid & 63, w = __builtin_amdgcn_readfirstlane(tid >> 6), r = lane & 31, hh = lane >> 5;
     const int nc = pass == 0 ? 4 : 32, c = cg % nc;
     const bool hasF = pass != 0 || c != 0, hasB = pass != 0 || c != nc - 1;
     const bf16_t* PR = (const bf16_t*)(p.ws + WS_PROJ) + (size_t)(cg * 64) * NPROJ;
     ldsp raw = lds, img = lds + 69632, vT = lds + 139264; LAS float* ref = (LAS float*)(lds + 157696); LAS float* red = (LAS float*)(lds + 158720);
-    stage_nat(raw, 272, PR + C_GF + h * 128, NPROJ, 64, 4, tid);
-    stage_nat(raw + 17408, 272, PR + C_GB + h * 128, NPROJ, 64, 4, tid);
-    stage_nat(raw + 34816, 272, PR + C_HQ + h * 128, NPROJ, 64, 4, tid);
-    stage_tr(vT, 144, PR + C_HI + h * 128, NPROJ, 64, 128, tid, [](int) { return 1.0f; });
+    { NatBuf<64, 4> bf, bb, bq; TrBuf<64, 128> bv;
+      nat_load(bf, PR + C_GF + h * 128, NPROJ, tid); nat_load(bb, PR + C_GB + h * 128, NPROJ, tid); nat_load(bq, PR + C_HQ + h * 128, NPROJ, tid); tr_load(bv, PR + C_HI + h * 128, NPROJ, tid);
+      nat_store(bf, raw, 272, tid); nat_store(bb, raw + 17408, 272, tid); nat_store(bq, raw + 34816, 272, tid); tr_store(bv, vT, 144, tid, [](int) { return 1.0f; }); }
     __syncthreads();
     if (tid < 256) {
         const int dir = tid >> 7, dk = tid & 127;
@@ -704,10 +735,10 @@
 #undef SCAN_B
 #undef SCAN_C
 #define SCAN_A { int tid = threadIdx.x; asm volatile("" : "+v"(tid)); const int n_ = scan_nitems(blockIdx.x, G); \
-    for (int k_ = 0; k_ < n_; ++k_) { const int it_ = scan_item(blockIdx.x, G, k_); if (it_ < 128) ret_stage_a(p, lds, pass, it_, tid); else hg_stage_a(p, lds, pass, it_ - 128, tid); } }
-#define SCAN_B { int tid = threadIdx.x; asm volatile("" : "+v"(tid)); ret_stage_b(p, pass, tid, G); hg_stage_b(p, pass, tid, G); }
+    for (int k_ = 0; k_ < n_; ++k_) { const int it_ = scan_item(blockIdx.x, G, k_); int t2_ = tid; asm volatile("" : "+v"(t2_)); if (it_ < 128) ret_stage_a(p, lds, pass, it_, t2_); else hg_stage_a(p, lds, pass, it_ - 128, t2_); } }
+#define SCAN_B { int tid = threadIdx.x; asm volatile("" : "+v"(tid)); scan_stage_b(p, pass, tid, G); }
 #define SCAN_C { int tid = threadIdx.x; asm volatile("" : "+v"(tid)); const int n_ = scan_nitems(blockIdx.x, G); \
-    for (int k_ = 0; k_ < n_; ++k_) { const int it_ = scan_item(blockIdx.x, G, k_); if (it_ < 128) ret_stage_c(p, lds, pass, it_, tid); else hg_stage_c(p, lds, pass, it_ - 128, tid); } }
+    for (int k_ = 0; k_ < n_; ++k_) { const int it_ = scan_item(blockIdx.x, G, k_); int t2_ = tid; asm volatile("" : "+v"(t2_)); if (it_ < 128) ret_stage_c(p, lds, pass, it_, t2_); else hg_stage_c(p, lds, pass, it_ - 128, t2_); } }
 
 constexpr int NWAVES = 8;
 constexpr int LDS_BYTES = 163840;
@@ -735,6 +766,24 @@
         u32x4 o; o.x = pk2(s[0 * 33], s[1 * 33]); o.y = pk2(s[2 * 33], s[3 * 33]); o.z = pk2(s[4 * 33], s[5 * 33]); o.w = pk2(s[6 * 33], s[7 * 33]);
         *(u32x4*)(WT + (size_t)map_row(mode, n0 + n) * Kdst + koff + k0 + 8 * c) = o; }
     asm volatile("s_waitcnt lgkmcnt(0)" ::: "memory");
+}
+constexpr int I13 = 16 * 176, I2 = 44 * 32, IWIN = 16 * 256, IWG = 16 * 64, ISQ = 16 * 32;
+constexpr int CV_G0 = I13, CV_G1 = I13 + I2 + I13 + I2, CV_ALL = 2 * I13 + 2 * I2 + IWIN + IWG + 3 * ISQ;
+DEVI void convert_items(const P& p, ldsp lds, int lane, int wave, int first, int last, int worker, int nworkers) {
+    LAS float* scr = (LAS float*)(lds + 32768 + wave * 8704);
+    unsigned char* ws = p.ws;
+    for (int it = first + worker * NWAVES + wave; it < last; it += nworkers * NWAVES) {
+        int r = it;
+        if (r < I13) { transpose_item(p.in[9], 5632, 0, (bf16_t*)(ws + WS_W13A), 1024, 0, 1, scr, r, 176, lane); continue; } r -= I13;
+        if (r < I2) { transpose_item(p.in[10], 1024, 0, (bf16_t*)(ws + WS_W2A), 2816, 0, 0, scr, r, 32, lane); continue; } r -= I2;
+        if (r < I13) { transpose_item(p.in[11], 5632, 0, (bf16_t*)(ws + WS_W13B), 1024, 0, 1, scr, r, 176, lane); continue; } r -= I13;
+        if (r < I2) { transpose_item(p.in[12], 1024, 0, (bf16_t*)(ws + WS_W2B), 2816, 0, 0, scr, r, 32, lane); continue; } r -= I2;
+        if (r < IWIN) { transpose_item(p.in[13], WIN_N, 0, (bf16_t*)(ws + WS_WIN), 1024, 0, 2, scr, r, 256, lane); continue; } r -= IWIN;
+        if (r < IWG) { transpose_item(p.in[13], WIN_N, W_GR, (bf16_t*)(ws + WS_WG), 1024, 0, 0, scr, r, 64, lane); continue; } r -= IWG;
+        if (r < ISQ) { transpose_item(p.in[17], 1024, 0, (bf16_t*)(ws + WS_WR), 1024, 0, 0, scr, r, 32, lane); continue; } r -= ISQ;
+        if (r < ISQ) { transpose_item(p.in[18], 1024, 0, (bf16_t*)(ws + WS_WH), 1024, 0, 0, scr, r, 32, lane); continue; } r -= ISQ;
+        transpose_item(p.in[19], 1024, 0, (bf16_t*)(ws + WS_WO), 1024, 0, 0, scr, r, 32, lane);
+    }
 }
 DEVI void phase_prologue(const P& p, ldsp lds, int tid, int lane, int wave, int G) {
     if ((int)blockIdx.x < 144) {
@@ -772,23 +821,7 @@
             float* rt = (float*)(p.ws + WS_ROPE); rt[i * 2] = (float)c; rt[i * 2 + 1] = (float)s;
         }
     }
-    LAS float* scr = (LAS float*)(lds + 32768 + wave * 8704);
-    const int gw = blockIdx.x * NWAVES + wave, NGW = G * NWAVES;
-    constexpr int I13 = 16 * 176, I2 = 44 * 32, IWIN = 16 * 256, IWG = 16 * 64, ISQ = 16 * 32;
-    constexpr int NITEMS = 2 * I13 + 2 * I2 + IWIN + IWG + 3 * ISQ;
-    unsigned char* ws = p.ws;
-    for (int it = gw; it < NITEMS; it += NGW) {
-        int r = it;
-        if (r < I13) { transpose_item(p.in[9], 5632, 0, (bf16_t*)(ws + WS_W13A), 1024, 0, 1, scr, r, 176, lane); continue; } r -= I13;
-        if (r < I13) { transpose_item(p.in[11], 5632, 0, (bf16_t*)(ws + WS_W13B), 1024, 0, 1, scr, r, 176, lane); continue; } r -= I13;
-        if (r < I2) { transpose_item(p.in[10], 1024, 0, (bf16_t*)(ws + WS_W2A), 2816, 0, 0, scr, r, 32, lane); continue; } r -= I2;
-        if (r < I2) { transpose_item(p.in[12], 1024, 0, (bf16_t*)(ws + WS_W2B), 2816, 0, 0, scr, r, 32, lane); continue; } r -= I2;
-        if (r < IWIN) { transpose_item(p.in[13], WIN_N, 0, (bf16_t*)(ws + WS_WIN), 1024, 0, 2, scr, r, 256, lane); continue; } r -= IWIN;
-        if (r < IWG) { transpose_item(p.in[13], WIN_N, W_GR, (bf16_t*)(ws + WS_WG), 1024, 0, 0, scr, r, 64, lane); continue; } r -= IWG;
-        if (r < ISQ) { transpose_item(p.in[17], 1024, 0, (bf16_t*)(ws + WS_WR), 1024, 0, 0, scr, r, 32, lane); continue; } r -= ISQ;
-        if (r < ISQ) { transpose_item(p.in[18], 1024, 0, (bf16_t*)(ws + WS_WH), 1024, 0, 0, scr, r, 32, lane); continue; } r -= ISQ;
-        transpose_item(p.in[19], 1024, 0, (bf16_t*)(ws + WS_WO), 1024, 0, 0, scr, r, 32, lane);
-    }
+    convert_items(p, lds, lane, wave, 0, CV_G0, blockIdx.x, G);
 }
 
 DEVI void phase_modnorm(const P& p, int which, int lane, int wave, int G) {
@@ -912,8 +945,14 @@
 #define TIDS int tid = threadIdx.x; asm volatile("" : "+v"(tid)); const int lane = tid & 63, wave = __builtin_amdgcn_readfirstlane(tid >> 6); (void)lane; (void)wave;
     PH(0) { if (PHMASK & 1) { TIDS phase_prologue(p, lds, tid, lane, wave, G); } } SYNC(0);
     PH(1) { if (PHMASK & 2) { TIDS phase_modnorm(p, 0, lane, wave, G); } } SYNC(1);
-    PH(2) { if (PHMASK & 4) GEMM_UP(WS_W13A); } SYNC(2);
-    PH(3) { if (PHMASK & 8) GEMM_RES(WS_PROJ, WS_W2A, FF, p.in[0], p.in[1], 2, 0.5f); } SYNC(3);
+    PH(2) { if (PHMASK & 4) GEMM_UP(WS_W13A);
+        { const int idle0 = (MT / 256) * (2 * FF / 256) - 4 * G;
+          if (G == 256 && (int)blockIdx.x >= idle0) { TIDS convert_items(p, lds, lane, wave, CV_G0, CV_G1, blockIdx.x - idle0, G - idle0); }
+          else if (G != 256) { TIDS convert_items(p, lds, lane, wave, CV_G0, CV_G1, blockIdx.x, G); } } } SYNC(2);
+    PH(3) { if (PHMASK & 8) GEMM_RES(WS_PROJ, WS_W2A, FF, p.in[0], p.in[1], 2, 0.5f);
+        { const int idle0 = (MT / 256) * (D / 256);
+          if (G == 256 && (int)blockIdx.x >= idle0) { TIDS convert_items(p, lds, lane, wave, CV_G1, CV_ALL, blockIdx.x - idle0, G - idle0); }
+          else if (G != 256) { TIDS convert_items(p, lds, lane, wave, CV_G1, CV_ALL, blockIdx.x, G); } } } SYNC(3);
     PH(4) { if (PHMASK & 2) { TIDS phase_modnorm(p, 1, lane, wave, G); } } SYNC(4);
     for (int pass = 0; pass < 3; ++pass) {
         const int b = 5 + 4 * pass;
```

Result: faster. 1.476 ms (-3.0%).
